# Kernel tuning notes

Measured on AMD Instinct MI355X. Metric: run time of the kernel, lower is better.

## Reference

```python
import math
import jax
import jax.numpy as jnp
from jax import lax
import numpy as np


D_MODEL = 1024
BATCH = 4
SEQ = 4096
DEPTH = 2
DEC_BATCH = 2
DEC_SEQ = 16384

GRID_W = 64
PLE_DIM = 256
D_FF = 2816
QBLK = 128
NORM_EPS = 1e-6
ROPE_THETA = 10000.0
NEG_INF = -1e30

HA = 8
Q_RANK = 256
KV_RANK = 128
NOPE_A = 64
ROPE_A = 32
V_A = 64
QK_A = NOPE_A + ROPE_A

HD = 64
DIL_PAIRS = ((128, 1), (512, 4), (2048, 16))
N_GROUPS_B = 3
HPG_B = 4
N_HEADS_B = N_GROUPS_B * HPG_B
T5_BUCKETS = 32
T5_MAX_DIST = 1024

HC = 8
KVC = 2
GC = HC // KVC

N_BRANCH = 3
A_COLS = Q_RANK + KV_RANK + ROPE_A
B_COLS = 3 * N_HEADS_B * HD
C_COLS = (HC + 2 * KVC) * HD
IN_COLS = A_COLS + B_COLS + C_COLS


def rmsnorm(x, g):
    xf = x.astype(jnp.float32)
    y = xf * lax.rsqrt(jnp.mean(xf * xf, axis=-1, keepdims=True) + NORM_EPS)
    return (y * g.astype(jnp.float32)).astype(x.dtype)


def swiglu(x, w_in, w_out):
    a, b = jnp.split(x @ w_in, 2, axis=-1)
    return (jax.nn.silu(a) * b) @ w_out


def rope(x, pos):
    half = x.shape[-1] // 2
    freqs = (ROPE_THETA ** (-np.arange(half) / half)).astype(np.float32)
    ang = pos.astype(jnp.float32)[:, None] * jnp.asarray(freqs)[None, :]
    cos = jnp.cos(ang)[:, None, :].astype(x.dtype)
    sin = jnp.sin(ang)[:, None, :].astype(x.dtype)
    x1, x2 = x[..., :half], x[..., half:]
    return jnp.concatenate([x1 * cos - x2 * sin, x1 * sin + x2 * cos], axis=-1)


def dense_attn(q, k, v, scale):
    B, S, Hk, G, dk = q.shape
    nq = S // QBLK
    qb = q.reshape(B, nq, QBLK, Hk, G, dk).transpose(1, 0, 2, 3, 4, 5)

    def one_block(qi):
        s = jnp.einsum('bqhgd,bkhd->bhgqk', qi, k).astype(jnp.float32) * scale
        p = jax.nn.softmax(s, axis=-1).astype(v.dtype)
        return jnp.einsum('bhgqk,bkhd->bqhgd', p, v)

    o = lax.map(one_block, qb)
    return o.transpose(1, 0, 2, 3, 4, 5).reshape(B, S, Hk, G, v.shape[-1])


def t5_bucket(rel):
    nb = T5_BUCKETS // 2
    max_exact = nb // 2
    n = np.abs(rel)
    large = max_exact + (np.log(np.maximum(n, 1) / max_exact) / math.log(T5_MAX_DIST / max_exact) * (nb - max_exact)).astype(np.int32)
    large = np.minimum(large, nb - 1)
    return (rel > 0).astype(np.int32) * nb + np.where(n < max_exact, n, large).astype(np.int32)


def local_attn(q, k, v, bias, R):
    N, L, H, dh = q.shape
    nb = -(-L // R)
    Lp = nb * R
    qp = jnp.pad(q, ((0, 0), (0, Lp - L), (0, 0), (0, 0))).reshape(N, nb, R, H, dh)
    kpad = ((0, 0), (R, Lp - L + R), (0, 0), (0, 0))
    kb = jnp.pad(k, kpad).reshape(N, nb + 2, R, H, dh)
    vb = jnp.pad(v, kpad).reshape(N, nb + 2, R, H, dh)
    kw = jnp.concatenate([kb[:, :-2], kb[:, 1:-1], kb[:, 2:]], axis=2)
    vw = jnp.concatenate([vb[:, :-2], vb[:, 1:-1], vb[:, 2:]], axis=2)
    qpos = np.arange(Lp).reshape(nb, R)[:, :, None]
    kpos = (np.arange(nb)[:, None] * R - R + np.arange(3 * R)[None, :])[:, None, :]
    valid = (np.abs(kpos - qpos) <= R) & (kpos >= 0) & (kpos < L)
    s = jnp.einsum('nbqhd,nbkhd->nbhqk', qp, kw).astype(jnp.float32) * (dh ** -0.5) + bias
    s = jnp.where(jnp.asarray(valid)[None, :, None], s, NEG_INF)
    lse = jax.nn.logsumexp(s, axis=-1)
    p = jnp.exp(s - lse[..., None]).astype(v.dtype)
    o = jnp.einsum('nbhqk,nbkhd->nbqhd', p, vw).reshape(N, Lp, H, dh)[:, :L]
    lse = lse.transpose(0, 1, 3, 2).reshape(N, Lp, H)[:, :L]
    return o, lse


def dilated_group(q, k, v, tab, window, dil):
    B, S, H, dh = q.shape
    R = window // (2 * dil)
    L = S // dil

    def split(t):
        return t.reshape(B, L, dil, H, dh).transpose(0, 2, 1, 3, 4).reshape(B * dil, L, H, dh)

    qi = np.arange(R)[:, None]
    kj = np.arange(3 * R)[None, :]
    bucket = t5_bucket((kj - R - qi) * dil)
    bias = jnp.transpose(tab[bucket], (2, 0, 1)).astype(jnp.float32)
    o, lse = local_attn(split(q), split(k), split(v), bias, R)
    o = o.reshape(B, dil, L, H, dh).transpose(0, 2, 1, 3, 4).reshape(B, S, H, dh)
    lse = lse.reshape(B, dil, L, H).transpose(0, 2, 1, 3).reshape(B, S, H)
    return o, lse


def mla_mixer(a_in, pos, g_cq, g_ckv, w_uq, w_ukv, g_q, g_k):
    B, S, _ = a_in.shape
    c_q = rmsnorm(a_in[..., :Q_RANK], g_cq)
    c_kv = rmsnorm(a_in[..., Q_RANK:Q_RANK + KV_RANK], g_ckv)
    k_rope = a_in[..., Q_RANK + KV_RANK:][:, :, None, :]
    q = (c_q @ w_uq).reshape(B, S, HA, QK_A)
    kv = (c_kv @ w_ukv).reshape(B, S, HA, NOPE_A + V_A)
    q_nope = rmsnorm(q[..., :NOPE_A], g_q[:NOPE_A])
    q_rope = rope(rmsnorm(q[..., NOPE_A:], g_q[NOPE_A:]), pos)
    k_nope = rmsnorm(kv[..., :NOPE_A], g_k[:NOPE_A])
    k_rope = rope(rmsnorm(k_rope, g_k[NOPE_A:]), pos)
    q = jnp.concatenate([q_nope, q_rope], axis=-1)
    k = jnp.concatenate([k_nope, jnp.broadcast_to(k_rope, (B, S, HA, ROPE_A))], axis=-1)
    v = kv[..., NOPE_A:]
    o = dense_attn(q[:, :, :, None, :], k, v, QK_A ** -0.5)
    return o.reshape(B, S, HA * V_A)


def dilated_mixer(b_in, g_q, g_k, rel_bias):
    B, S, _ = b_in.shape
    qkv = b_in.reshape(B, S, 3, N_GROUPS_B, HPG_B, HD)
    q = rmsnorm(qkv[:, :, 0], g_q)
    k = rmsnorm(qkv[:, :, 1], g_k)
    v = qkv[:, :, 2]
    outs = []
    lses = []
    for g, (window, dil) in enumerate(DIL_PAIRS):
        tab = rel_bias[:, g * HPG_B:(g + 1) * HPG_B]
        o, l = dilated_group(q[:, :, g], k[:, :, g], v[:, :, g], tab, window, dil)
        outs.append(o)
        lses.append(l)
    outs = jnp.stack(outs, axis=0)
    lses = jnp.stack(lses, axis=0)
    alpha = jax.nn.softmax(lses, axis=0).astype(outs.dtype)
    o = jnp.sum(alpha[..., None] * outs, axis=0)
    return o.reshape(B, S, HPG_B * HD)


def axial_rope(t, row_pos, col_pos):
    h = t.shape[-1] // 2
    return jnp.concatenate([rope(t[..., :h], row_pos), rope(t[..., h:], col_pos)], axis=-1)


def axial_gqa_mixer(c_in, row_pos, col_pos, g_q, g_k):
    B, S, _ = c_in.shape
    q = c_in[..., :HC * HD].reshape(B, S, HC, HD)
    k = c_in[..., HC * HD:(HC + KVC) * HD].reshape(B, S, KVC, HD)
    v = c_in[..., (HC + KVC) * HD:].reshape(B, S, KVC, HD)
    q = axial_rope(rmsnorm(q, g_q), row_pos, col_pos)
    k = axial_rope(rmsnorm(k, g_k), row_pos, col_pos)
    o = dense_attn(q.reshape(B, S, KVC, GC, HD), k, v, HD ** -0.5)
    return o.reshape(B, S, HC * HD)


def _layer(x, pe, W, i, pos, row_pos, col_pos):
    B, S, _ = x.shape
    x = x + 0.5 * swiglu(rmsnorm(x, W['g_ffn1'][i]), W['w_ffn1_in'][i], W['w_ffn1_out'][i])
    u = rmsnorm(x, W['g_mix'][i])
    proj = u @ W['w_in'][i]
    a_in = proj[..., :A_COLS]
    b_in = proj[..., A_COLS:A_COLS + B_COLS]
    c_in = proj[..., A_COLS + B_COLS:]
    o_a = mla_mixer(a_in, pos, W['g_cq'][i], W['g_ckv'][i], W['w_uq'][i], W['w_ukv'][i], W['g_qa'][i], W['g_ka'][i])
    o_b = dilated_mixer(b_in, W['g_qb'][i], W['g_kb'][i], W['rel_bias'])
    o_c = axial_gqa_mixer(c_in, row_pos, col_pos, W['g_qc'][i], W['g_kc'][i])
    gates = jax.nn.sigmoid(u @ W['w_gate'][i] + W['b_gate'][i]).reshape(B, S, N_BRANCH, D_MODEL)
    merged = (gates[:, :, 0] * (o_a @ W['w_oa'][i])
              + gates[:, :, 1] * (o_b @ W['w_ob'][i])
              + gates[:, :, 2] * (o_c @ W['w_oc'][i]))
    x = x + merged @ W['w_out'][i]
    x = x + 0.5 * swiglu(rmsnorm(x, W['g_ffn2'][i]), W['w_ffn2_in'][i], W['w_ffn2_out'][i])
    g = jax.nn.sigmoid(rmsnorm(x, W['g_ple'][i]) @ W['w_pg'][i])
    return x + g * (pe @ W['w_ple'][i])


def _trunk(x, p, W):
    S = x.shape[1]
    rows = S // GRID_W
    pos = jnp.arange(S, dtype=jnp.int32)
    row_pos = jnp.repeat(jnp.arange(rows, dtype=jnp.int32), GRID_W)
    col_pos = pos % GRID_W
    for i in range(DEPTH):
        x = _layer(x, p[i], W, i, pos, row_pos, col_pos)
    return x


def setup_inputs(seed: int = 0) -> dict:
    key = jax.random.key(seed)
    keys = jax.random.split(key, 32)
    cnt = [0]

    def nk():
        k = keys[cnt[0]]
        cnt[0] += 1
        return k

    def nrm(shape, fan_in):
        return jax.random.normal(nk(), shape, jnp.float32) * (fan_in ** -0.5)

    def gain(shape):
        return 1.0 + 0.05 * jax.random.normal(nk(), shape, jnp.float32)

    L = DEPTH
    return {
        'x_prompt': jax.random.normal(nk(), (BATCH, SEQ, D_MODEL), jnp.float32),
        'x_sample': jax.random.normal(nk(), (DEC_BATCH, DEC_SEQ, D_MODEL), jnp.float32),
        'p_prompt': jax.random.normal(nk(), (DEPTH, BATCH, SEQ, PLE_DIM), jnp.float32),
        'p_sample': jax.random.normal(nk(), (DEPTH, DEC_BATCH, DEC_SEQ, PLE_DIM), jnp.float32),
        'g_ffn1': gain((L, D_MODEL)),
        'w_ffn1_in': nrm((L, D_MODEL, 2 * D_FF), D_MODEL),
        'w_ffn1_out': nrm((L, D_FF, D_MODEL), D_FF),
        'g_mix': gain((L, D_MODEL)),
        'w_in': nrm((L, D_MODEL, IN_COLS), D_MODEL),
        'g_cq': gain((L, Q_RANK)),
        'g_ckv': gain((L, KV_RANK)),
        'w_uq': nrm((L, Q_RANK, HA * QK_A), Q_RANK),
        'w_ukv': nrm((L, KV_RANK, HA * (NOPE_A + V_A)), KV_RANK),
        'g_qa': gain((L, QK_A)),
        'g_ka': gain((L, QK_A)),
        'g_qb': gain((L, HD)),
        'g_kb': gain((L, HD)),
        'rel_bias': 0.5 * jax.random.normal(nk(), (T5_BUCKETS, N_HEADS_B), jnp.float32),
        'g_qc': gain((L, HD)),
        'g_kc': gain((L, HD)),
        'w_gate': nrm((L, D_MODEL, N_BRANCH * D_MODEL), D_MODEL),
        'b_gate': 0.1 * jax.random.normal(nk(), (L, N_BRANCH * D_MODEL), jnp.float32),
        'w_oa': nrm((L, HA * V_A, D_MODEL), HA * V_A),
        'w_ob': nrm((L, HPG_B * HD, D_MODEL), HPG_B * HD),
        'w_oc': nrm((L, HC * HD, D_MODEL), HC * HD),
        'w_out': nrm((L, D_MODEL, D_MODEL), D_MODEL),
        'g_ffn2': gain((L, D_MODEL)),
        'w_ffn2_in': nrm((L, D_MODEL, 2 * D_FF), D_MODEL),
        'w_ffn2_out': nrm((L, D_FF, D_MODEL), D_FF),
        'g_ple': gain((L, D_MODEL)),
        'w_pg': nrm((L, D_MODEL, D_MODEL), D_MODEL),
        'w_ple': nrm((L, PLE_DIM, D_MODEL), PLE_DIM),
    }


def reference(x_prompt, x_sample, p_prompt, p_sample, g_ffn1, w_ffn1_in, w_ffn1_out, g_mix, w_in,
              g_cq, g_ckv, w_uq, w_ukv, g_qa, g_ka, g_qb, g_kb, rel_bias, g_qc, g_kc,
              w_gate, b_gate, w_oa, w_ob, w_oc, w_out, g_ffn2, w_ffn2_in, w_ffn2_out,
              g_ple, w_pg, w_ple):
    W = dict(g_ffn1=g_ffn1, w_ffn1_in=w_ffn1_in, w_ffn1_out=w_ffn1_out, g_mix=g_mix, w_in=w_in,
             g_cq=g_cq, g_ckv=g_ckv, w_uq=w_uq, w_ukv=w_ukv, g_qa=g_qa, g_ka=g_ka,
             g_qb=g_qb, g_kb=g_kb, rel_bias=rel_bias, g_qc=g_qc, g_kc=g_kc,
             w_gate=w_gate, b_gate=b_gate, w_oa=w_oa, w_ob=w_ob, w_oc=w_oc, w_out=w_out,
             g_ffn2=g_ffn2, w_ffn2_in=w_ffn2_in, w_ffn2_out=w_ffn2_out,
             g_ple=g_ple, w_pg=w_pg, w_ple=w_ple)
    y_prompt = _trunk(x_prompt, p_prompt, W)
    y_sample = _trunk(x_sample, p_sample, W)
    return (y_prompt, y_sample)
```

## Files before the change

kernel.hip:

```cpp
#include <hip/hip_runtime.h>
#include <hip/hip_cooperative_groups.h>
#include <stdint.h>
#include <cstdio>
namespace cg = cooperative_groups;

typedef unsigned short bf16_t;
typedef short bf16x8 __attribute__((ext_vector_type(8)));
typedef float f32x16 __attribute__((ext_vector_type(16)));
typedef float f32x4 __attribute__((ext_vector_type(4)));
typedef float f32x2 __attribute__((ext_vector_type(2)));
typedef unsigned u32x4 __attribute__((ext_vector_type(4)));
typedef unsigned u32x2 __attribute__((ext_vector_type(2)));
typedef __bf16 bf16x2_t __attribute__((ext_vector_type(2)));
#define DI __device__ __forceinline__
#define MFMA(a, b, c) __builtin_amdgcn_mfma_f32_32x32x16_bf16((a), (b), (c), 0, 0, 0)

constexpr int TC = 16384;
constexpr int DM = 1024;
constexpr int DFF = 2816;
constexpr float EPS = 1e-6f;
constexpr float LOG2E = 1.4426950408889634f;
constexpr float LN2 = 0.6931471805599453f;
constexpr int NTHREADS = 256;

constexpr size_t W_FFN1_IN = 0;
constexpr size_t W_FFN1_OUT = W_FFN1_IN + (size_t)5632 * 1024;
constexpr size_t W_IN = W_FFN1_OUT + (size_t)1024 * 2816;
constexpr size_t W_GATE = W_IN + (size_t)3584 * 1024;
constexpr size_t W_UQ = W_GATE + (size_t)3072 * 1024;
constexpr size_t W_UKV = W_UQ + (size_t)768 * 256;
constexpr size_t W_OA = W_UKV + (size_t)1024 * 128;
constexpr size_t W_OB = W_OA + (size_t)1024 * 512;
constexpr size_t W_OC = W_OB + (size_t)1024 * 256;
constexpr size_t W_OUT = W_OC + (size_t)1024 * 512;
constexpr size_t W_FFN2_IN = W_OUT + (size_t)1024 * 1024;
constexpr size_t W_FFN2_OUT = W_FFN2_IN + (size_t)5632 * 1024;
constexpr size_t W_PG = W_FFN2_OUT + (size_t)1024 * 2816;
constexpr size_t W_PLE = W_PG + (size_t)1024 * 1024;
constexpr size_t W_LAYER = W_PLE + (size_t)1024 * 256;

constexpr size_t AL(size_t x) { return (x + 255) & ~(size_t)255; }
constexpr size_t OFF_W = 0;
constexpr size_t OFF_BAR = AL(OFF_W + 2 * W_LAYER * 2);
constexpr size_t OFF_ROPE = AL(OFF_BAR + 16384);
constexpr size_t OFF_BIAS = AL(OFF_ROPE + (size_t)16384 * 16 * 8);
constexpr size_t OFF_SS = AL(OFF_BIAS + 12 * 132 * 4);
constexpr size_t OFF_XB = AL(OFF_SS + (size_t)3 * 6 * TC * 4);
constexpr size_t OFF_XB2 = AL(OFF_XB + (size_t)TC * 1024 * 2);
constexpr size_t OFF_PEB = AL(OFF_XB2 + (size_t)TC * 1024 * 2);
constexpr size_t OFF_BIG = AL(OFF_PEB + (size_t)2 * TC * 256 * 2);
constexpr size_t OFF_ACT = OFF_BIG;
constexpr size_t OFF_CQ = OFF_BIG;
constexpr size_t OFF_CKV = AL(OFF_CQ + (size_t)TC * 256 * 2);
constexpr size_t OFF_QA = AL(OFF_CKV + (size_t)TC * 128 * 2);
constexpr size_t OFF_KA = AL(OFF_QA + (size_t)TC * 768 * 2);
constexpr size_t OFF_VTA = AL(OFF_KA + (size_t)TC * 768 * 2);
constexpr size_t OFF_QB = AL(OFF_VTA + (size_t)TC * 512 * 2);
constexpr size_t OFF_KB = AL(OFF_QB + (size_t)TC * 768 * 2);
constexpr size_t OFF_VTB = AL(OFF_KB + (size_t)TC * 768 * 2);
constexpr size_t OFF_QC = AL(OFF_VTB + (size_t)TC * 768 * 2);
constexpr size_t OFF_KC = AL(OFF_QC + (size_t)TC * 512 * 2);
constexpr size_t OFF_VTC = AL(OFF_KC + (size_t)TC * 128 * 2);
constexpr size_t OFF_OA = AL(OFF_VTC + (size_t)TC * 128 * 2);
constexpr size_t OFF_OBG = AL(OFF_OA + (size_t)TC * 512 * 2);
constexpr size_t OFF_LSE = AL(OFF_OBG + (size_t)TC * 768 * 2);
constexpr size_t OFF_OB = AL(OFF_LSE + (size_t)TC * 12 * 4);
constexpr size_t OFF_OC = AL(OFF_OB + (size_t)TC * 256 * 2);
constexpr size_t OFF_MRG = AL(OFF_OC + (size_t)TC * 512 * 2);
constexpr size_t OFF_END = AL(OFF_MRG + (size_t)TC * 1024 * 2);
static_assert(OFF_END < (size_t)500 * 1024 * 1024, "workspace too large");
static_assert(OFF_ACT + (size_t)TC * DFF * 2 <= OFF_END, "act fits");

struct Params {
  const float* in[32];
  float* out;
  char* ws;
};

constexpr int LROW = 144;
constexpr int STAGE_OP = 128 * LROW;
constexpr int STAGE = 2 * STAGE_OP;
constexpr int CLD = 132;
constexpr int OFF_RR = 2 * STAGE;
constexpr int LDS_BYTES = 2 * STAGE + 1024;
static_assert(128 * CLD * 4 <= OFF_RR, "lds");

DI int tid_() { int t = threadIdx.x; asm volatile("" : "+v"(t)); return t; }
DI unsigned pk2(float a, float b) { f32x2 v = {a, b}; bf16x2_t r = __builtin_convertvector(v, bf16x2_t); return __builtin_bit_cast(unsigned, r); }
DI bf16_t f2bf(float a) { return (bf16_t)(pk2(a, 0.f) & 0xffffu); }
DI float bf2f(bf16_t v) { return __uint_as_float(((unsigned)v) << 16); }
DI float sigmoidf_(float x) { return 1.0f / (1.0f + __expf(-x)); }

DI int map_col(int map, int n) {
  switch (map) {
    case 0: return n;
    case 1: { int t = n >> 7, w = n & 127; return w < 64 ? t * 64 + w : DFF + t * 64 + (w - 64); }
    case 2: { int slot = n >> 6, d = n & 63; if (slot < 6) return n; if (slot == 6) return d < 32 ? 384 + d : -1; if (slot < 55) return 416 + (n - 448); return -1; }
    case 3: { if (n < 512) return (n >> 6) * 96 + (n & 63); int i = n - 512; return (i >> 5) * 96 + 64 + (i & 31); }
    default: { if (n < 512) return (n >> 6) * 128 + (n & 63); int i = n - 512; return (i >> 6) * 128 + 64 + (i & 63); }
  }
}

DI void transpose_mat(const float* __restrict__ src, int ld_src, bf16_t* __restrict__ dst, int N, int K, const float* __restrict__ gain, int map, float* lds, int rot) {
  const int ntk = K >> 6, ntn = N >> 6, nt = ntk * ntn;
  const int tid = tid_(), c = tid & 63, rq = tid >> 6;
  int b0 = (int)blockIdx.x - (rot % (int)gridDim.x); if (b0 < 0) b0 += gridDim.x;
  for (int t = b0; t < nt; t += gridDim.x) {
    const int tn = t / ntk, tk = t - tn * ntk;
    const int n0 = tn << 6, k0 = tk << 6;
    const int sc = map_col(map, n0 + c);
#pragma unroll 4
    for (int r = 0; r < 16; ++r) {
      const int kk = r * 4 + rq;
      float v = 0.f;
      if (sc >= 0) { v = src[(size_t)(k0 + kk) * ld_src + sc]; if (gain) v *= gain[k0 + kk]; }
      lds[c * 65 + kk] = v;
    }
    __syncthreads();
#pragma unroll 4
    for (int r = 0; r < 16; ++r) {
      const int nn = r * 4 + rq;
      dst[(size_t)(n0 + nn) * K + k0 + c] = f2bf(lds[nn * 65 + c]);
    }
    __syncthreads();
  }
}

template <int NJ> DI void zero_acc(f32x16 (&acc)[2][NJ]) {
#pragma unroll
  for (int i = 0; i < 2; ++i)
#pragma unroll
    for (int j = 0; j < NJ; ++j)
#pragma unroll
      for (int r = 0; r < 16; ++r) acc[i][j][r] = 0.f;
}

template <int NJ> DI void gemm_mainloop(const bf16_t* __restrict__ A, int lda, const bf16_t* __restrict__ Bt, int ldb, int K, f32x16 (&acc)[2][NJ], char* lds) {
  const int tid = tid_(), lane = tid & 63, w = tid >> 6, wm = w >> 1, wn = w & 1;
  const int lr = tid >> 3, lc = tid & 7;
  const bf16_t* ap = A + (size_t)lr * lda + lc * 8;
  const bf16_t* bp = Bt + (size_t)lr * ldb + lc * 8;
  const size_t astep = (size_t)32 * lda, bstep = (size_t)32 * ldb;
  constexpr int NB = 2 * NJ;
  u32x4 ra0[4], rb0[NB], ra1[4], rb1[NB];
  const int wofs = lr * LROW + lc * 16;
  const int a_rd = (wm * 64 + (lane & 31)) * LROW + (lane >> 5) * 16;
  const int b_rd = STAGE_OP + (wn * 32 * NJ + (lane & 31)) * LROW + (lane >> 5) * 16;
#define GL1_(RA, RB, i) { RA[i] = *(const u32x4*)(ap + (i) * astep); if ((i) < NB) RB[(i) < NB ? (i) : 0] = *(const u32x4*)(bp + (i) * bstep); }
#define LS1_(RA, RB, ST, i) { char* sn_ = lds + (ST) * STAGE; *(u32x4*)(sn_ + wofs + (i) * 32 * LROW) = RA[i]; \
                              if ((i) < NB) *(u32x4*)(sn_ + STAGE_OP + wofs + (i) * 32 * LROW) = RB[(i) < NB ? (i) : 0]; }
#define RF_(ks) { fa0 = *(const bf16x8*)(st_ + a_rd + (ks) * 32); fa1 = *(const bf16x8*)(st_ + a_rd + 32 * LROW + (ks) * 32); \
      _Pragma("unroll") for (int j = 0; j < NJ; ++j) fb[j] = *(const bf16x8*)(st_ + b_rd + j * 32 * LROW + (ks) * 32); }
#define STEP_(ST, DOL, RAL, RBL, DOS, RAS, RBS) { const char* st_ = lds + (ST) * STAGE; \
    bf16x8 fa0, fa1, fb[NJ]; RF_(0); \
    _Pragma("unroll") for (int ks = 0; ks < 4; ++ks) { \
      if (DOL) GL1_(RAL, RBL, ks); \
      const bf16x8 ca0 = fa0, ca1 = fa1; bf16x8 cb[NJ]; \
      _Pragma("unroll") for (int j = 0; j < NJ; ++j) cb[j] = fb[j]; \
      if (ks < 3) RF_(ks + 1); \
      _Pragma("unroll") for (int j = 0; j < NJ; ++j) { acc[0][j] = MFMA(ca0, cb[j], acc[0][j]); acc[1][j] = MFMA(ca1, cb[j], acc[1][j]); } \
      if (DOS) LS1_(RAS, RBS, 1 - (ST), ks); \
      __builtin_amdgcn_sched_barrier(0); } \
    if (DOL) { ap += 64; bp += 64; } }
#pragma unroll
  for (int i = 0; i < 4; ++i) GL1_(ra0, rb0, i);
  ap += 64; bp += 64;
#pragma unroll
  for (int i = 0; i < 4; ++i) GL1_(ra1, rb1, i);
  ap += 64; bp += 64;
#pragma unroll
  for (int i = 0; i < 4; ++i) LS1_(ra0, rb0, 0, i);
  __syncthreads();
  const int nk = K >> 6;
  for (int kt = 0; kt < nk; kt += 2) {
    const bool l0 = (kt + 2 < nk), l1 = (kt + 3 < nk);
    STEP_(0, l0, ra0, rb0, true, ra1, rb1);
    __syncthreads();
    STEP_(1, l1, ra1, rb1, l0, ra0, rb0);
    __syncthreads();
  }
#undef GL1_
#undef LS1_
#undef STEP_
#undef RF_
}

template <int NJ> DI void acc_to_lds(const f32x16 (&acc)[2][NJ], float* cl) {
  const int tid = tid_(), lane = tid & 63, w = tid >> 6, wm = w >> 1, wn = w & 1, h = lane >> 5, c = lane & 31;
#pragma unroll
  for (int i = 0; i < 2; ++i)
#pragma unroll
    for (int j = 0; j < NJ; ++j)
#pragma unroll
      for (int r = 0; r < 16; ++r) {
        const int row = wm * 64 + i * 32 + (r & 3) + 8 * (r >> 2) + 4 * h;
        cl[row * CLD + wn * 32 * NJ + j * 32 + c] = acc[i][j][r];
      }
}

template <int NJ> DI void resid_epilogue(float* __restrict__ x, bf16_t* __restrict__ xb, float* __restrict__ ssn, int mt, int nt, const float* cl, float scale) {
  constexpr int LPR = 16 * NJ, RPP = 256 / LPR, NP = 128 / RPP;
  const int tid = tid_(), c4 = (tid & (LPR - 1)) * 4, r0 = tid / LPR;
#pragma unroll 4
  for (int it = 0; it < NP; ++it) {
    const int row = r0 + RPP * it;
    const f32x4 c = *(const f32x4*)(cl + row * CLD + c4);
    const size_t gi = (size_t)(mt * 128 + row) * DM + nt * (64 * NJ) + c4;
    f32x4 xv = *(const f32x4*)(x + gi);
    xv = xv + scale * c;
    *(f32x4*)(x + gi) = xv;
    u32x2 p; p.x = pk2(xv[0], xv[1]); p.y = pk2(xv[2], xv[3]);
    *(u32x2*)(xb + gi) = p;
    float s_ = xv[0] * xv[0] + xv[1] * xv[1] + xv[2] * xv[2] + xv[3] * xv[3];
    if (NJ == 2) s_ += __shfl_xor(s_, 16);
    s_ += __shfl_xor(s_, 8); s_ += __shfl_xor(s_, 4); s_ += __shfl_xor(s_, 2); s_ += __shfl_xor(s_, 1);
    if ((tid & (LPR - 1)) == 0) atomicAdd(ssn + mt * 128 + row, s_);
  }
}

#define XB_TMO      128
#define XB_XCNT(j)  (256  + 64 * (j))
#define XB_XSUB(j)  (1280 + 64 * (j))
#define XB_XGEN(j)  (2304 + 64 * (j))
#define XB_TOP      3328
#define XB_TOPGEN   3392
#define XCD_BAR_WORDS 3456
#define XB_SPIN_CAP (1u << 22)
#define LAS __attribute__((address_space(3)))
DI unsigned xb_ld(unsigned* p)              { return __hip_atomic_load(p, __ATOMIC_RELAXED, __HIP_MEMORY_SCOPE_AGENT); }
DI unsigned xb_add(unsigned* p, unsigned v) { return __hip_atomic_fetch_add(p, v, __ATOMIC_RELAXED, __HIP_MEMORY_SCOPE_AGENT); }
DI unsigned xb_xcc_id() { return (unsigned)__builtin_amdgcn_s_getreg((3 << 11) | 20) & 0xFu; }
#define XB_SPIN(cond, bar) do { unsigned _sp = 0; while (cond) { __builtin_amdgcn_s_sleep(1); \
    if ((++_sp & 255u) == 0u) { if (xb_ld(&(bar)[XB_TMO])) break; if (_sp > XB_SPIN_CAP) { atomicAdd(&(bar)[XB_TMO], 1u); break; } } } } while (0)
struct XcdBarrier { unsigned* bar; unsigned x; volatile LAS unsigned* st; };
DI XcdBarrier xcd_barrier_post(unsigned* bar, volatile LAS unsigned* st) {
  XcdBarrier b; b.bar = bar; b.x = xb_xcc_id(); b.st = st;
  if (threadIdx.x == 0) (void)xb_add(&bar[XB_XCNT(b.x)], 1u);
  return b;
}
DI void xcd_barrier_complete(unsigned* bar, unsigned x, unsigned& nloc, unsigned& nx) {
  const unsigned G = gridDim.x * gridDim.y * gridDim.z;
  unsigned sum, cnt, mine, sp = 0u;
  for (;;) {
    sum = 0u; cnt = 0u; mine = 0u;
#pragma unroll
    for (unsigned j = 0; j < 16; ++j) { const unsigned c = xb_ld(&bar[XB_XCNT(j)]); sum += c; cnt += (c > 0u) ? 1u : 0u; mine = (j == x) ? c : mine; }
    if (sum == G) break;
    __builtin_amdgcn_s_sleep(1);
    if ((++sp & 255u) == 0u) { if (xb_ld(&bar[XB_TMO])) break; if (sp > XB_SPIN_CAP) { atomicAdd(&bar[XB_TMO], 1u); break; } }
  }
  nloc = mine > 0u ? mine : 1u; nx = cnt > 0u ? cnt : 1u;
}
DI void xcd_barrier(const XcdBarrier& b) {
  asm volatile("s_waitcnt vmcnt(0)" ::: "memory");
  __syncthreads();
  if (threadIdx.x == 0) {
    unsigned* bar = b.bar;
    __builtin_amdgcn_s_waitcnt(0);
    unsigned nloc = b.st[0], nx = b.st[1];
    if (nloc == 0u) { xcd_barrier_complete(bar, b.x, nloc, nx); b.st[0] = nloc; b.st[1] = nx; }
    const unsigned old = xb_add(&bar[XB_XSUB(b.x)], 1u);
    const unsigned gen = old / nloc;
    if (old + 1u == (gen + 1u) * nloc) {
      __builtin_amdgcn_fence(__ATOMIC_RELEASE, "agent");
      asm volatile("s_waitcnt vmcnt(0)" ::: "memory");
      const unsigned og = xb_add(&bar[XB_TOP], 1u);
      const unsigned tg = og / nx;
      if (og + 1u == (tg + 1u) * nx) xb_add(&bar[XB_TOPGEN], 1u);
      else XB_SPIN(xb_ld(&bar[XB_TOPGEN]) == tg, bar);
      __builtin_amdgcn_fence(__ATOMIC_ACQUIRE, "agent");
      xb_add(&bar[XB_XGEN(b.x)], 1u);
      asm volatile("s_waitcnt vmcnt(0)" ::: "memory");
    } else {
      XB_SPIN(xb_ld(&bar[XB_XGEN(b.x)]) == gen, bar);
      __builtin_amdgcn_fence(__ATOMIC_ACQUIRE, "agent");
      asm volatile("s_waitcnt vmcnt(0)" ::: "memory");
    }
  }
  __syncthreads();
}

struct Ctx {
  const Params* p;
  int chunk, layer;
  int S, sshift;
  float* x;
  const float* xin;
  const float* pe0; size_t pe_ls;
  char* ws;
  char* lds;
};
DI bf16_t* wsb(const Ctx& c, size_t off) { return (bf16_t*)(c.ws + off); }
DI float* ss_site(const Ctx& c, int layer, int site) { return (float*)(c.ws + OFF_SS) + ((size_t)layer * 6 + site) * TC; }
DI const bf16_t* wgt(const Ctx& c, size_t off) { return (const bf16_t*)(c.ws + OFF_W) + (size_t)c.layer * W_LAYER + off; }
DI const float* inl(const Ctx& c, int idx, size_t per_layer) { return c.p->in[idx] + (size_t)c.layer * per_layer; }

DI void phase_ffn_in(const Ctx& c, const bf16_t* A, size_t woff, int site) {
  const bf16_t* Bt = wgt(c, woff);
  bf16_t* act = wsb(c, OFF_ACT);
  const float* ss = ss_site(c, c.layer, site);
  float* cl = (float*)c.lds; float* rr = (float*)(c.lds + OFF_RR);
  const int tid = tid_();
  const int xcd_ = blockIdx.x & 7, slot_ = blockIdx.x >> 3, nslot_ = gridDim.x >> 3;
  for (int j_ = slot_; j_ < 16 * 44; j_ += nslot_) {
    const int mt = xcd_ * 16 + (j_ & 15), nt = j_ >> 4;
    f32x16 acc[2][2]; zero_acc<2>(acc);
    gemm_mainloop<2>(A + (size_t)mt * 128 * DM, DM, Bt + (size_t)nt * 128 * DM, DM, DM, acc, c.lds);
    acc_to_lds<2>(acc, cl);
    if (tid < 128) rr[tid] = rsqrtf(ss[mt * 128 + tid] * (1.0f / DM) + EPS);
    __syncthreads();
    const int c4 = (tid & 15) * 4, r0 = tid >> 4;
#pragma unroll 2
    for (int it = 0; it < 8; ++it) {
      const int row = r0 + 16 * it;
      const float r = rr[row];
      const f32x4 a = *(const f32x4*)(cl + row * CLD + c4);
      const f32x4 b = *(const f32x4*)(cl + row * CLD + 64 + c4);
      float o[4];
#pragma unroll
      for (int e = 0; e < 4; ++e) { const float av = a[e] * r, bv = b[e] * r; o[e] = av * sigmoidf_(av) * bv; }
      u32x2 pq; pq.x = pk2(o[0], o[1]); pq.y = pk2(o[2], o[3]);
      *(u32x2*)(act + (size_t)(mt * 128 + row) * DFF + nt * 64 + c4) = pq;
    }
    __syncthreads();
  }
}

DI void phase_resid_gemm(const Ctx& c, const bf16_t* A, int K, size_t woff, float scale, float* ssn) {
  const bf16_t* Bt = wgt(c, woff);
  bf16_t* xb = wsb(c, OFF_XB);
  float* cl = (float*)c.lds;
  const int xcd_ = blockIdx.x & 7, slot_ = blockIdx.x >> 3, nslot_ = gridDim.x >> 3;
  for (int j_ = slot_; j_ < 16 * 8; j_ += nslot_) {
    const int mt = xcd_ * 16 + (j_ & 15), nt = j_ >> 4;
    f32x16 acc[2][2]; zero_acc<2>(acc);
    gemm_mainloop<2>(A + (size_t)mt * 128 * K, K, Bt + (size_t)nt * 128 * K, K, K, acc, c.lds);
    acc_to_lds<2>(acc, cl);
    __syncthreads();
    resid_epilogue<2>(c.x, xb, ssn, mt, nt, cl, scale);
    __syncthreads();
  }
}

DI void load_slot(const float* cl, int row, int col0, float (&v)[64]) {
#pragma unroll
  for (int q = 0; q < 16; ++q) { const f32x4 t = *(const f32x4*)(cl + row * CLD + col0 + q * 4); v[4 * q] = t[0]; v[4 * q + 1] = t[1]; v[4 * q + 2] = t[2]; v[4 * q + 3] = t[3]; }
}
template <int N> DI void store_bf16(bf16_t* dst, const float* v) {
#pragma unroll
  for (int q = 0; q < N / 8; ++q) { u32x4 p; p.x = pk2(v[8 * q], v[8 * q + 1]); p.y = pk2(v[8 * q + 2], v[8 * q + 3]); p.z = pk2(v[8 * q + 4], v[8 * q + 5]); p.w = pk2(v[8 * q + 6], v[8 * q + 7]); *(u32x4*)(dst + 8 * q) = p; }
}
template <int N> DI void rmsnorm_inplace(float* v, const float* __restrict__ g) {
  float s = 0.f;
#pragma unroll
  for (int i = 0; i < N; ++i) s += v[i] * v[i];
  const float r = rsqrtf(s * (1.0f / N) + EPS);
#pragma unroll
  for (int i = 0; i < N; ++i) v[i] = v[i] * r * g[i];
}
DI void rope32(float* v, const f32x2* __restrict__ tab  ) {
#pragma unroll
  for (int i = 0; i < 16; ++i) { const f32x2 cs = tab[i]; const float x1 = v[i], x2 = v[i + 16]; v[i] = x1 * cs.x - x2 * cs.y; v[i + 16] = x1 * cs.y + x2 * cs.x; }
}
DI void vt_write(const float* cl, const float* rr, int col0, int u, bf16_t* dst_row  , int dsh, int L, int pos0) {
  const int d = u & 63, th = u >> 6;
  float v[64];
#pragma unroll
  for (int i = 0; i < 64; ++i) v[i] = cl[(th * 64 + i) * CLD + col0 + d] * rr[th * 64 + i];
  const int p0 = pos0 + th * 64;
  if (dsh == 0) {
    store_bf16<64>(dst_row + p0, v);
  } else if (dsh == 2) {
#pragma unroll
    for (int rr_ = 0; rr_ < 4; ++rr_) {
      float t[16];
#pragma unroll
      for (int a = 0; a < 16; ++a) t[a] = v[4 * a + rr_];
      store_bf16<16>(dst_row + rr_ * L + (p0 >> 2), t);
    }
  } else {
#pragma unroll
    for (int rr_ = 0; rr_ < 16; ++rr_) {
      u32x2 p; p.x = pk2(v[rr_], v[16 + rr_]); p.y = pk2(v[32 + rr_], v[48 + rr_]);
      *(u32x2*)(dst_row + rr_ * L + (p0 >> 4)) = p;
    }
  }
}

DI void phase_proj(const Ctx& c) {
  const bf16_t* A = wsb(c, OFF_XB);
  const bf16_t* Bt = wgt(c, W_IN);
  const float* ss = ss_site(c, c.layer, 1);
  float* ss_cq = ss_site(c, c.layer, 4);
  float* ss_ckv = ss_site(c, c.layer, 5);
  float* cl = (float*)c.lds; float* rr = (float*)(c.lds + OFF_RR);
  const f32x2* rope = (const f32x2*)(c.ws + OFF_ROPE);
  const int tid0 = tid_();
  const int S = c.S, sshift = c.sshift;
  const int xcd_ = blockIdx.x & 7, slot_ = blockIdx.x >> 3, nslot_ = gridDim.x >> 3;
  for (int j_ = slot_; j_ < 16 * 28; j_ += nslot_) {
    const int mt = xcd_ * 16 + (j_ & 15), nt = j_ >> 4;
    f32x16 acc[2][2]; zero_acc<2>(acc);
    gemm_mainloop<2>(A + (size_t)mt * 128 * DM, DM, Bt + (size_t)nt * 128 * DM, DM, DM, acc, c.lds);
    acc_to_lds<2>(acc, cl);
    const int tid = tid_(), half = __builtin_amdgcn_readfirstlane(tid >> 7), u = tid & 127;
    if (tid < 128) rr[tid] = rsqrtf(ss[mt * 128 + tid] * (1.0f / DM) + EPS);
    __syncthreads();
    const int slot = nt * 2 + half, col0 = half * 64;
    const int tl0 = mt * 128, seq = tl0 >> sshift, pos0 = tl0 & (S - 1);
    const bool is_vb = (slot >= 31 && slot < 43), is_vc = (slot == 53 || slot == 54);
    if (is_vb) {
      const int hb = slot - 31, dsh = 2 * (hb >> 2);
      bf16_t* dst = wsb(c, OFF_VTB) + ((size_t)(seq * 12 + hb) * 64 + (u & 63)) * S;
      vt_write(cl, rr, col0, u, dst, dsh, S >> dsh, pos0);
    } else if (is_vc) {
      const int hv = slot - 53;
      bf16_t* dst = wsb(c, OFF_VTC) + ((size_t)(seq * 2 + hv) * 64 + (u & 63)) * S;
      vt_write(cl, rr, col0, u, dst, 0, S, pos0);
    } else if (slot < 55) {
      const int row = u, tl = tl0 + row, pos = pos0 + row;
      const float r = rr[row];
      float v[64];
      load_slot(cl, row, col0, v);
#pragma unroll
      for (int i = 0; i < 64; ++i) v[i] *= r;
      if (slot < 6) {
        float s = 0.f;
#pragma unroll
        for (int i = 0; i < 64; ++i) s += v[i] * v[i];
        if (slot < 4) { store_bf16<64>(wsb(c, OFF_CQ) + (size_t)tl * 256 + slot * 64, v); atomicAdd(ss_cq + tl, s); }
        else { store_bf16<64>(wsb(c, OFF_CKV) + (size_t)tl * 128 + (slot - 4) * 64, v); atomicAdd(ss_ckv + tl, s); }
      } else if (slot == 6) {
        rmsnorm_inplace<32>(v, inl(c, 14, 96) + 64);
        rope32(v, rope + (size_t)pos * 16);
        bf16_t* dst = wsb(c, OFF_KA) + ((size_t)(seq * 8) * S + pos) * 96 + 64;
#pragma unroll
        for (int hh = 0; hh < 8; ++hh) store_bf16<32>(dst + (size_t)hh * S * 96, v);
      } else if (slot < 31) {
        const bool isq = slot < 19;
        const int hb = isq ? slot - 7 : slot - 19, dsh = 2 * (hb >> 2), L = S >> dsh;
        rmsnorm_inplace<64>(v, inl(c, isq ? 15 : 16, 64));
        const int srow = (pos & ((1 << dsh) - 1)) * L + (pos >> dsh);
        bf16_t* dst = wsb(c, isq ? OFF_QB : OFF_KB) + ((size_t)(seq * 12 + hb) * S + srow) * 64;
        store_bf16<64>(dst, v);
      } else {
        const bool isq = slot < 51;
        rmsnorm_inplace<64>(v, inl(c, isq ? 18 : 19, 64));
        bf16_t* dst = isq ? wsb(c, OFF_QC) + ((size_t)(seq * 8 + (slot - 43)) * S + pos) * 64
                          : wsb(c, OFF_KC) + ((size_t)(seq * 2 + (slot - 51)) * S + pos) * 64;
        asm volatile("" ::: "memory");
        rope32(v, rope + (size_t)(pos >> 6) * 16);
        store_bf16<32>(dst, v);
        asm volatile("" ::: "memory");
        rope32(v + 32, rope + (size_t)(pos & 63) * 16);
        store_bf16<32>(dst + 32, v + 32);
      }
    }
    __syncthreads();
  }
}

DI void phase_mlaup(const Ctx& c) {
  const float* ss_cq = ss_site(c, c.layer, 4);
  const float* ss_ckv = ss_site(c, c.layer, 5);
  float* cl = (float*)c.lds; float* rr = (float*)(c.lds + OFF_RR);
  const f32x2* rope = (const f32x2*)(c.ws + OFF_ROPE);
  const int tid0 = tid_();
  const int S = c.S, sshift = c.sshift;
  const int xcd_ = blockIdx.x & 7, slot_ = blockIdx.x >> 3, nslot_ = gridDim.x >> 3;
  for (int j_ = slot_; j_ < 16 * 14; j_ += nslot_) {
    const int mt = xcd_ * 16 + (j_ & 15), nt = j_ >> 4;
    const bool isq = nt < 6;
    f32x16 acc[2][2]; zero_acc<2>(acc);
    if (isq) gemm_mainloop<2>(wsb(c, OFF_CQ) + (size_t)mt * 128 * 256, 256, wgt(c, W_UQ) + (size_t)nt * 128 * 256, 256, 256, acc, c.lds);
    else gemm_mainloop<2>(wsb(c, OFF_CKV) + (size_t)mt * 128 * 128, 128, wgt(c, W_UKV) + (size_t)(nt - 6) * 128 * 128, 128, 128, acc, c.lds);
    acc_to_lds<2>(acc, cl);
    const int tid = tid_(), half = __builtin_amdgcn_readfirstlane(tid >> 7), u = tid & 127;
    if (tid < 128) rr[tid] = isq ? rsqrtf(ss_cq[mt * 128 + tid] * (1.0f / 256) + EPS) : rsqrtf(ss_ckv[mt * 128 + tid] * (1.0f / 128) + EPS);
    __syncthreads();
    const int col0 = half * 64;
    const int tl0 = mt * 128, seq = tl0 >> sshift, pos0 = tl0 & (S - 1);
    if (!isq && nt >= 10) {
      const int hv = (nt - 10) * 2 + half;
      bf16_t* dst = wsb(c, OFF_VTA) + ((size_t)(seq * 8 + hv) * 64 + (u & 63)) * S;
      vt_write(cl, rr, col0, u, dst, 0, S, pos0);
    } else {
      const int row = u, pos = pos0 + row;
      const float r = rr[row];
      float v[64];
      load_slot(cl, row, col0, v);
#pragma unroll
      for (int i = 0; i < 64; ++i) v[i] *= r;
      if (isq && nt < 4) {
        const int hh = nt * 2 + half;
        rmsnorm_inplace<64>(v, inl(c, 13, 96));
        store_bf16<64>(wsb(c, OFF_QA) + ((size_t)(seq * 8 + hh) * S + pos) * 96, v);
      } else if (isq) {
        const int h0 = ((nt - 4) * 2 + half) * 2;
        rmsnorm_inplace<32>(v, inl(c, 13, 96) + 64);
        rmsnorm_inplace<32>(v + 32, inl(c, 13, 96) + 64);
        rope32(v, rope + (size_t)pos * 16);
        rope32(v + 32, rope + (size_t)pos * 16);
        store_bf16<32>(wsb(c, OFF_QA) + ((size_t)(seq * 8 + h0) * S + pos) * 96 + 64, v);
        store_bf16<32>(wsb(c, OFF_QA) + ((size_t)(seq * 8 + h0 + 1) * S + pos) * 96 + 64, v + 32);
      } else {
        const int hh = (nt - 6) * 2 + half;
        rmsnorm_inplace<64>(v, inl(c, 14, 96));
        store_bf16<64>(wsb(c, OFF_KA) + ((size_t)(seq * 8 + hh) * S + pos) * 96, v);
      }
    }
    __syncthreads();
  }
}

template <int DQK, bool BAND, int QT>
DI void attn_item(const bf16_t* __restrict__ Q, const bf16_t* __restrict__ Kp, const bf16_t* __restrict__ Vt, int ldv,
                  int kbeg, int kend, int q0, const float* bias_g, float scale_log2,
                  bf16_t* __restrict__ out, size_t out_rs, float* __restrict__ lse, int lse_rs, char* lds) {
  constexpr int KROW = DQK * 2 + 16;
  constexpr int KST = 64 * KROW, VST = 64 * LROW, ST = KST + VST;
  constexpr int NKS = DQK / 16;
  constexpr int KV4 = DQK / 8;
  constexpr int NKL = (64 * KV4) / 256;
  constexpr int WQ = 32 * QT;
  const int tid = tid_(), lane = tid & 63, w = tid >> 6, h = lane >> 5, ql = lane & 31;
  float* bias_l = (float*)(lds + 2 * ST);
  if (BAND) { if (tid < 129) bias_l[tid] = bias_g[tid]; }
  bf16x8 qf[QT][NKS];
#pragma unroll
  for (int qt = 0; qt < QT; ++qt)
#pragma unroll
    for (int ks = 0; ks < NKS; ++ks) qf[qt][ks] = *(const bf16x8*)(Q + (size_t)(w * WQ + qt * 32 + ql) * DQK + ks * 16 + h * 8);
  f32x16 o[2][QT];
#pragma unroll
  for (int a = 0; a < 2; ++a)
#pragma unroll
    for (int b = 0; b < QT; ++b)
#pragma unroll
      for (int r = 0; r < 16; ++r) o[a][b][r] = 0.f;
  float m[QT], l[QT];
#pragma unroll
  for (int qt = 0; qt < QT; ++qt) { m[qt] = -1e30f; l[qt] = 0.f; }
  u32x4 rk[NKL], rv[2];
  const int vrow0 = tid >> 3, vch = tid & 7;
  auto gload = [&](int kt) {
#pragma unroll
    for (int i = 0; i < NKL; ++i) { const int idx = tid + i * 256, kr = idx / KV4, kc = idx - kr * KV4; rk[i] = *(const u32x4*)(Kp + (size_t)(kt + kr) * DQK + kc * 8); }
#pragma unroll
    for (int i = 0; i < 2; ++i) rv[i] = *(const u32x4*)(Vt + (size_t)(vrow0 + 32 * i) * ldv + kt + vch * 8);
  };
  auto lstore = [&](char* st) {
#pragma unroll
    for (int i = 0; i < NKL; ++i) { const int idx = tid + i * 256, kr = idx / KV4, kc = idx - kr * KV4; *(u32x4*)(st + kr * KROW + kc * 16) = rk[i]; }
#pragma unroll
    for (int i = 0; i < 2; ++i) *(u32x4*)(st + KST + (vrow0 + 32 * i) * LROW + vch * 16) = rv[i];
  };
  gload(kbeg);
  lstore(lds);
  __syncthreads();
  const int pr = (ql & ~12) | ((ql & 4) << 1) | ((ql & 8) >> 1);
  const int k_rd = pr * KROW + h * 16;
  const int v_rd = KST + ql * LROW + h * 16;
  const int qw0 = q0 + w * WQ;
  int it = 0;
  for (int kt = kbeg; kt < kend; kt += 64, ++it) {
    const char* st = lds + (it & 1) * ST;
    const bool more = (kt + 64 < kend);
    if (more) gload(kt + 64);
    bool need = true;
    if (BAND) need = (kt + 63 >= qw0 - 64) && (kt <= qw0 + WQ - 1 + 64);
    if (need) {
      f32x16 s[2][QT];
#pragma unroll
      for (int a = 0; a < 2; ++a)
#pragma unroll
        for (int b = 0; b < QT; ++b)
#pragma unroll
          for (int r = 0; r < 16; ++r) s[a][b][r] = 0.f;
#pragma unroll
      for (int ks = 0; ks < NKS; ++ks) {
        const bf16x8 k0 = *(const bf16x8*)(st + k_rd + ks * 32);
        const bf16x8 k1 = *(const bf16x8*)(st + k_rd + 32 * KROW + ks * 32);
#pragma unroll
        for (int qt = 0; qt < QT; ++qt) {
          s[0][qt] = MFMA(k0, qf[qt][ks], s[0][qt]);
          s[1][qt] = MFMA(k1, qf[qt][ks], s[1][qt]);
        }
      }
      bf16x8 pf[QT][4];
#pragma unroll
      for (int qt = 0; qt < QT; ++qt) {
        float mx = -1e30f;
#pragma unroll
        for (int a = 0; a < 2; ++a)
#pragma unroll
          for (int r = 0; r < 16; ++r) {
            float v = s[a][qt][r] * scale_log2;
            if (BAND) {
              const int kidx = kt + 32 * a + (r & 7) + 8 * h + 16 * (r >> 3);
              const int rel = kidx - (qw0 + qt * 32 + ql);
              const bool ok = (rel >= -64) && (rel <= 64);
              const int bi = ok ? rel + 64 : 0;
              v = ok ? v + bias_l[bi] : -1e30f;
            }
            s[a][qt][r] = v;
            mx = fmaxf(mx, v);
          }
        mx = fmaxf(mx, __shfl_xor(mx, 32));
        const float mn = fmaxf(m[qt], mx);
        const float alpha = __builtin_amdgcn_exp2f(m[qt] - mn);
        m[qt] = mn;
        float ls = 0.f;
#pragma unroll
        for (int a = 0; a < 2; ++a) {
#pragma unroll
          for (int r = 0; r < 16; ++r) { const float pv = __builtin_amdgcn_exp2f(s[a][qt][r] - mn); s[a][qt][r] = pv; ls += pv; }
#pragma unroll
          for (int s2 = 0; s2 < 2; ++s2) {
            u32x4 pk;
            pk.x = pk2(s[a][qt][8 * s2 + 0], s[a][qt][8 * s2 + 1]);
            pk.y = pk2(s[a][qt][8 * s2 + 2], s[a][qt][8 * s2 + 3]);
            pk.z = pk2(s[a][qt][8 * s2 + 4], s[a][qt][8 * s2 + 5]);
            pk.w = pk2(s[a][qt][8 * s2 + 6], s[a][qt][8 * s2 + 7]);
            pf[qt][a * 2 + s2] = __builtin_bit_cast(bf16x8, pk);
          }
        }
        l[qt] = l[qt] * alpha + ls;
#pragma unroll
        for (int r = 0; r < 16; ++r) { o[0][qt][r] *= alpha; o[1][qt][r] *= alpha; }
      }
#pragma unroll
      for (int ks = 0; ks < 4; ++ks) {
        const bf16x8 v0 = *(const bf16x8*)(st + v_rd + ks * 32);
        const bf16x8 v1 = *(const bf16x8*)(st + v_rd + 32 * LROW + ks * 32);
#pragma unroll
        for (int qt = 0; qt < QT; ++qt) {
          o[0][qt] = MFMA(v0, pf[qt][ks], o[0][qt]);
          o[1][qt] = MFMA(v1, pf[qt][ks], o[1][qt]);
        }
      }
    }
    if (more) lstore(lds + ((it + 1) & 1) * ST);
    __syncthreads();
  }
#pragma unroll
  for (int qt = 0; qt < QT; ++qt) {
    const float lt = l[qt] + __shfl_xor(l[qt], 32);
    const float inv = 1.0f / lt;
    const int qi = w * WQ + qt * 32 + ql;
    bf16_t* orow = out + (size_t)qi * out_rs;
#pragma unroll
    for (int dt = 0; dt < 2; ++dt)
#pragma unroll
      for (int g = 0; g < 4; ++g) {
        u32x2 p; p.x = pk2(o[dt][qt][4 * g] * inv, o[dt][qt][4 * g + 1] * inv); p.y = pk2(o[dt][qt][4 * g + 2] * inv, o[dt][qt][4 * g + 3] * inv);
        *(u32x2*)(orow + dt * 32 + 8 * g + 4 * h) = p;
      }
    if (BAND) { if (h == 0) lse[(size_t)qi * lse_rs] = m[qt] * LN2 + __logf(lt); }
  }
}

constexpr int AQT = 1;
constexpr int QBLK = 128 * AQT;
DI void phase_attn(const Ctx& c) {
  const int S = c.S, nseq = TC / S, nqb = S / QBLK;
  const int n_mla = nseq * 8 * nqb, n_gqa = n_mla, n_dil = nseq * 12 * nqb;
  const float* bias = (const float*)(c.ws + OFF_BIAS);
  for (int item = blockIdx.x; item < n_mla + n_gqa + n_dil; item += gridDim.x) {
    if (item < n_mla) {
      const int hh = item & 7, rest = item >> 3, seq = rest / nqb, qb = rest - seq * nqb;
      const size_t hs = (size_t)(seq * 8 + hh) * S;
      attn_item<96, false, AQT>(wsb(c, OFF_QA) + (hs + qb * QBLK) * 96, wsb(c, OFF_KA) + hs * 96, wsb(c, OFF_VTA) + hs * 64, S,
                           0, S, 0, nullptr, 0.10206207261596577f * LOG2E,
                           wsb(c, OFF_OA) + ((size_t)seq * S + qb * QBLK) * 512 + hh * 64, 512, nullptr, 0, c.lds);
    } else if (item < n_mla + n_gqa) {
      const int i2 = item - n_mla;
      const int hq = i2 & 7, rest = i2 >> 3, seq = rest / nqb, qb = rest - seq * nqb;
      const size_t hs = (size_t)(seq * 8 + hq) * S, ks = (size_t)(seq * 2 + (hq >> 2)) * S;
      attn_item<64, false, AQT>(wsb(c, OFF_QC) + (hs + qb * QBLK) * 64, wsb(c, OFF_KC) + ks * 64, wsb(c, OFF_VTC) + ks * 64, S,
                           0, S, 0, nullptr, 0.125f * LOG2E,
                           wsb(c, OFF_OC) + ((size_t)seq * S + qb * QBLK) * 512 + hq * 64, 512, nullptr, 0, c.lds);
    } else {
      const int i2 = item - n_mla - n_gqa;
      const int hb = i2 % 12, rest = i2 / 12, seq = rest / nqb, blk = rest - seq * nqb;
      const int dsh = 2 * (hb >> 2), L = S >> dsh, dil = 1 << dsh;
      const int srow0 = blk * QBLK, rr = srow0 / L, l0 = srow0 - rr * L;
      const size_t hs = (size_t)(seq * 12 + hb) * S;
      int kb = l0 - 64; if (kb < 0) kb = 0;
      int ke = l0 + QBLK + 64; if (ke > L) ke = L;
      const size_t tok0 = (size_t)seq * S + (size_t)l0 * dil + rr;
      attn_item<64, true, AQT>(wsb(c, OFF_QB) + (hs + srow0) * 64, wsb(c, OFF_KB) + (hs + (size_t)rr * L) * 64, wsb(c, OFF_VTB) + hs * 64 + (size_t)rr * L, S,
                          kb, ke, l0, bias + hb * 132, 0.125f * LOG2E,
                          wsb(c, OFF_OBG) + tok0 * 768 + hb * 64, (size_t)dil * 768, (float*)(c.ws + OFF_LSE) + tok0 * 12 + hb, dil * 12, c.lds);
    }
    __syncthreads();
  }
}

DI void phase_combine(const Ctx& c) {
  const bf16_t* obg = wsb(c, OFF_OBG);
  const float* lse = (const float*)(c.ws + OFF_LSE);
  bf16_t* ob = wsb(c, OFF_OB);
  const int total = TC * 4 * 8;
  for (int idx = blockIdx.x * NTHREADS + tid_(); idx < total; idx += gridDim.x * NTHREADS) {
    const int d8 = idx & 7, j = (idx >> 3) & 3, tl = idx >> 5;
    const float l0 = lse[tl * 12 + j], l1 = lse[tl * 12 + 4 + j], l2 = lse[tl * 12 + 8 + j];
    const float mx = fmaxf(l0, fmaxf(l1, l2));
    float w0 = __expf(l0 - mx), w1 = __expf(l1 - mx), w2 = __expf(l2 - mx);
    const float inv = 1.0f / (w0 + w1 + w2);
    w0 *= inv; w1 *= inv; w2 *= inv;
    const u32x4 a = *(const u32x4*)(obg + (size_t)tl * 768 + j * 64 + d8 * 8);
    const u32x4 b = *(const u32x4*)(obg + (size_t)tl * 768 + (4 + j) * 64 + d8 * 8);
    const u32x4 d = *(const u32x4*)(obg + (size_t)tl * 768 + (8 + j) * 64 + d8 * 8);
    u32x4 r;
#pragma unroll
    for (int e = 0; e < 4; ++e) {
      const float lo = w0 * __uint_as_float(a[e] << 16) + w1 * __uint_as_float(b[e] << 16) + w2 * __uint_as_float(d[e] << 16);
      const float hi = w0 * __uint_as_float(a[e] & 0xffff0000u) + w1 * __uint_as_float(b[e] & 0xffff0000u) + w2 * __uint_as_float(d[e] & 0xffff0000u);
      r[e] = pk2(lo, hi);
    }
    *(u32x4*)(ob + (size_t)tl * 256 + j * 64 + d8 * 8) = r;
  }
}

DI void phase_merge(const Ctx& c) {
  const bf16_t* xb = wsb(c, OFF_XB);
  const float* ss = ss_site(c, c.layer, 1);
  const float* bgate = inl(c, 21, 3072);
  bf16_t* mrg = wsb(c, OFF_MRG);
  float* cl = (float*)c.lds; float* rr = (float*)(c.lds + OFF_RR);
  const int tid = tid_(), lane = tid & 63, w = tid >> 6, wm = w >> 1, wn = w & 1, h = lane >> 5, cc = lane & 31;
  const int xcd_ = blockIdx.x & 7, slot_ = blockIdx.x >> 3, nslot_ = gridDim.x >> 3;
  for (int j_ = slot_; j_ < 16 * 16; j_ += nslot_) {
    const int mt = xcd_ * 16 + (j_ & 15), nt = j_ >> 4;
    __syncthreads();
    if (tid < 128) rr[tid] = rsqrtf(ss[mt * 128 + tid] * (1.0f / DM) + EPS);
    f32x16 macc[2][1]; zero_acc<1>(macc);
#pragma unroll 1
    for (int k = 0; k < 3; ++k) {
      f32x16 gacc[2][1]; zero_acc<1>(gacc);
      gemm_mainloop<1>(xb + (size_t)mt * 128 * DM, DM, wgt(c, W_GATE) + (size_t)(k * 1024 + nt * 64) * DM, DM, DM, gacc, c.lds);
      const float bv = bgate[k * 1024 + nt * 64 + wn * 32 + cc];
#pragma unroll
      for (int i = 0; i < 2; ++i)
#pragma unroll
        for (int r = 0; r < 16; ++r) {
          const float rv = rr[wm * 64 + i * 32 + (r & 3) + 8 * (r >> 2) + 4 * h];
          gacc[i][0][r] = sigmoidf_(gacc[i][0][r] * rv + bv);
        }
      f32x16 acc[2][1]; zero_acc<1>(acc);
      const int Kk = (k == 1) ? 256 : 512;
      const bf16_t* Ao = wsb(c, k == 0 ? OFF_OA : (k == 1 ? OFF_OB : OFF_OC));
      const bf16_t* Wo = wgt(c, k == 0 ? W_OA : (k == 1 ? W_OB : W_OC));
      gemm_mainloop<1>(Ao + (size_t)mt * 128 * Kk, Kk, Wo + (size_t)nt * 64 * Kk, Kk, Kk, acc, c.lds);
#pragma unroll
      for (int i = 0; i < 2; ++i)
#pragma unroll
        for (int r = 0; r < 16; ++r) macc[i][0][r] += gacc[i][0][r] * acc[i][0][r];
    }
    acc_to_lds<1>(macc, cl);
    __syncthreads();
    const int c4 = (tid & 15) * 4, r0 = tid >> 4;
#pragma unroll 4
    for (int it = 0; it < 8; ++it) {
      const int row = r0 + 16 * it;
      const f32x4 v = *(const f32x4*)(cl + row * CLD + c4);
      u32x2 p; p.x = pk2(v[0], v[1]); p.y = pk2(v[2], v[3]);
      *(u32x2*)(mrg + (size_t)(mt * 128 + row) * DM + nt * 64 + c4) = p;
    }
    __syncthreads();
  }
}

DI void phase_ple(const Ctx& c) {
  const bf16_t* xb = wsb(c, OFF_XB);
  const float* ss = ss_site(c, c.layer, 3);
  float* ssn = ss_site(c, c.layer + 1, 0);
  const bf16_t* peb = wsb(c, OFF_PEB) + (size_t)c.layer * TC * 256;
  float* cl = (float*)c.lds; float* rr = (float*)(c.lds + OFF_RR);
  const int tid = tid_(), lane = tid & 63, w = tid >> 6, wm = w >> 1, h = lane >> 5;
  const int xcd_ = blockIdx.x & 7, slot_ = blockIdx.x >> 3, nslot_ = gridDim.x >> 3;
  for (int j_ = slot_; j_ < 16 * 16; j_ += nslot_) {
    const int mt = xcd_ * 16 + (j_ & 15), nt = j_ >> 4;
    if (tid < 128) rr[tid] = rsqrtf(ss[mt * 128 + tid] * (1.0f / DM) + EPS);
    f32x16 g[2][1]; zero_acc<1>(g);
    gemm_mainloop<1>(xb + (size_t)mt * 128 * DM, DM, wgt(c, W_PG) + (size_t)nt * 64 * DM, DM, DM, g, c.lds);
#pragma unroll
    for (int i = 0; i < 2; ++i)
#pragma unroll
      for (int r = 0; r < 16; ++r) {
        const float rv = rr[wm * 64 + i * 32 + (r & 3) + 8 * (r >> 2) + 4 * h];
        g[i][0][r] = sigmoidf_(g[i][0][r] * rv);
      }
    f32x16 acc[2][1]; zero_acc<1>(acc);
    gemm_mainloop<1>(peb + (size_t)mt * 128 * 256, 256, wgt(c, W_PLE) + (size_t)nt * 64 * 256, 256, 256, acc, c.lds);
#pragma unroll
    for (int i = 0; i < 2; ++i)
#pragma unroll
      for (int r = 0; r < 16; ++r) acc[i][0][r] *= g[i][0][r];
    acc_to_lds<1>(acc, cl);
    __syncthreads();
    resid_epilogue<1>(c.x, wsb(c, OFF_XB2), ssn, mt, nt, cl, 1.0f);
    __syncthreads();
  }
}

DI void phase_prologue(const Params& p, char* lds) {
  float* tl = (float*)lds;
  bf16_t* W = (bf16_t*)(p.ws + OFF_W);
  int rot = 0;
  for (int L = 0; L < 2; ++L) {
    bf16_t* wl = W + (size_t)L * W_LAYER;
    transpose_mat(p.in[5] + (size_t)L * 1024 * 5632, 5632, wl + W_FFN1_IN, 5632, 1024, p.in[4] + L * 1024, 1, tl, rot); rot += 88 * 16;
    transpose_mat(p.in[6] + (size_t)L * 2816 * 1024, 1024, wl + W_FFN1_OUT, 1024, 2816, nullptr, 0, tl, rot); rot += 16 * 44;
    transpose_mat(p.in[8] + (size_t)L * 1024 * 3488, 3488, wl + W_IN, 3584, 1024, p.in[7] + L * 1024, 2, tl, rot); rot += 56 * 16;
    transpose_mat(p.in[20] + (size_t)L * 1024 * 3072, 3072, wl + W_GATE, 3072, 1024, p.in[7] + L * 1024, 0, tl, rot); rot += 48 * 16;
    transpose_mat(p.in[11] + (size_t)L * 256 * 768, 768, wl + W_UQ, 768, 256, p.in[9] + L * 256, 3, tl, rot); rot += 12 * 4;
    transpose_mat(p.in[12] + (size_t)L * 128 * 1024, 1024, wl + W_UKV, 1024, 128, p.in[10] + L * 128, 4, tl, rot); rot += 16 * 2;
    transpose_mat(p.in[22] + (size_t)L * 512 * 1024, 1024, wl + W_OA, 1024, 512, nullptr, 0, tl, rot); rot += 16 * 8;
    transpose_mat(p.in[23] + (size_t)L * 256 * 1024, 1024, wl + W_OB, 1024, 256, nullptr, 0, tl, rot); rot += 16 * 4;
    transpose_mat(p.in[24] + (size_t)L * 512 * 1024, 1024, wl + W_OC, 1024, 512, nullptr, 0, tl, rot); rot += 16 * 8;
    transpose_mat(p.in[25] + (size_t)L * 1024 * 1024, 1024, wl + W_OUT, 1024, 1024, nullptr, 0, tl, rot); rot += 16 * 16;
    transpose_mat(p.in[27] + (size_t)L * 1024 * 5632, 5632, wl + W_FFN2_IN, 5632, 1024, p.in[26] + L * 1024, 1, tl, rot); rot += 88 * 16;
    transpose_mat(p.in[28] + (size_t)L * 2816 * 1024, 1024, wl + W_FFN2_OUT, 1024, 2816, nullptr, 0, tl, rot); rot += 16 * 44;
    transpose_mat(p.in[30] + (size_t)L * 1024 * 1024, 1024, wl + W_PG, 1024, 1024, p.in[29] + L * 1024, 0, tl, rot); rot += 16 * 16;
    transpose_mat(p.in[31] + (size_t)L * 256 * 1024, 1024, wl + W_PLE, 1024, 256, nullptr, 0, tl, rot); rot += 16 * 4;
  }
  const int gtid = blockIdx.x * NTHREADS + tid_(), gn = gridDim.x * NTHREADS;
  f32x2* rope = (f32x2*)(p.ws + OFF_ROPE);
  for (int idx = gtid; idx < 16384 * 16; idx += gn) {
    const int pos = idx >> 4, i = idx & 15;
    const float freq = (float)pow(10000.0, -(double)i / 16.0);
    const float ang = (float)pos * freq;
    f32x2 cs; cs.x = (float)cos((double)ang); cs.y = (float)sin((double)ang);
    rope[idx] = cs;
  }
  float* bias = (float*)(p.ws + OFF_BIAS);
  for (int idx = gtid; idx < 12 * 129; idx += gn) {
    const int hb = idx / 129, jj = idx - hb * 129;
    const int dil = 1 << (2 * (hb >> 2));
    const int rel = (jj - 64) * dil;
    const int n = rel < 0 ? -rel : rel;
    int b;
    if (n < 8) b = n;
    else { int lg = 8 + (int)(log((double)n / 8.0) / log(128.0) * 8.0); if (lg > 15) lg = 15; b = lg; }
    if (rel > 0) b += 16;
    bias[hb * 132 + jj] = p.in[17][b * 12 + hb] * LOG2E;
  }
}

DI void phase_init(const Ctx& c) {
  const int tid = tid_(), lane = tid & 63;
  const int gw = blockIdx.x * 4 + (tid >> 6), nw = gridDim.x * 4;
  bf16_t* xb = wsb(c, OFF_XB);
  float* ss0 = ss_site(c, 0, 0);
  for (int row = gw; row < TC; row += nw) {
    float s = 0.f;
#pragma unroll
    for (int i = 0; i < 4; ++i) {
      const size_t gi = (size_t)row * DM + i * 256 + lane * 4;
      const f32x4 v = *(const f32x4*)(c.xin + gi);
      *(f32x4*)(c.x + gi) = v;
      u32x2 p; p.x = pk2(v[0], v[1]); p.y = pk2(v[2], v[3]);
      *(u32x2*)(xb + gi) = p;
      s += v[0] * v[0] + v[1] * v[1] + v[2] * v[2] + v[3] * v[3];
    }
#pragma unroll
    for (int o = 32; o >= 1; o >>= 1) s += __shfl_xor(s, o);
    if (lane == 0) ss0[row] = s;
  }
  const int gtid = blockIdx.x * NTHREADS + tid, gn = gridDim.x * NTHREADS;
  float* ssall = (float*)(c.ws + OFF_SS);
  for (int idx = gtid + TC; idx < 3 * 6 * TC; idx += gn) ssall[idx] = 0.f;
  bf16_t* peb = wsb(c, OFF_PEB);
  for (int idx = gtid; idx < 2 * TC * 64; idx += gn) {
    const int L = idx / (TC * 64), r = idx - L * (TC * 64);
    const f32x4 v = *(const f32x4*)(c.pe0 + (size_t)L * c.pe_ls + (size_t)r * 4);
    u32x2 p; p.x = pk2(v[0], v[1]); p.y = pk2(v[2], v[3]);
    *(u32x2*)(peb + (size_t)idx * 4) = p;
  }
}

#ifndef ONLY
#define ONLY -1
#endif
#define PH(n) (ONLY < 0 || ONLY == (n))
#ifndef DUP
#define DUP -1
#endif
#if DUP == 200
#define GSYNC() do { xcd_barrier(xb); xcd_barrier(xb); } while (0)
#else
#define GSYNC() xcd_barrier(xb)
#endif
#define REP(n) for (int rep_ = 0; rep_ < ((DUP == (n) || (DUP == 100 && ((n) == 2 || (n) == 10))) ? 2 : 1); ++rep_)
__global__ void __launch_bounds__(NTHREADS, 2) mega_kernel(Params p) {
  extern __shared__ __attribute__((aligned(16))) char lds[];
  cg::grid_group grid = cg::this_grid();
  volatile LAS unsigned* xst = (volatile LAS unsigned*)(lds + OFF_RR + 512);
  if (threadIdx.x == 0) { xst[0] = 0u; xst[1] = 0u; }
  __syncthreads();
  const XcdBarrier xb = xcd_barrier_post((unsigned*)(p.ws + OFF_BAR), xst);
  REP(0) { if (PH(0)) phase_prologue(p, lds); grid.sync(); }
  for (int chunk = 0; chunk < 3; ++chunk) {
    Ctx c;
    c.p = &p; c.chunk = chunk; c.layer = 0; c.ws = p.ws; c.lds = lds;
    c.S = chunk == 0 ? 4096 : 16384; c.sshift = chunk == 0 ? 12 : 14;
    c.x = p.out + (size_t)chunk * TC * DM;
    c.xin = chunk == 0 ? p.in[0] : p.in[1] + (size_t)(chunk - 1) * TC * DM;
    c.pe0 = chunk == 0 ? p.in[2] : p.in[3] + (size_t)(chunk - 1) * TC * 256;
    c.pe_ls = chunk == 0 ? (size_t)TC * 256 : (size_t)2 * TC * 256;
    REP(1) { if (PH(1)) phase_init(c); GSYNC(); }
#pragma unroll 1
    for (int layer = 0; layer < 2; ++layer) {
      c.layer = layer;
      REP(2) { if (PH(2)) phase_ffn_in(c, wsb(c, layer == 0 ? OFF_XB : OFF_XB2), W_FFN1_IN, 0); GSYNC(); }
      REP(3) { if (PH(3)) phase_resid_gemm(c, wsb(c, OFF_ACT), DFF, W_FFN1_OUT, 0.5f, ss_site(c, layer, 1)); GSYNC(); }
      REP(4) { if (PH(4)) phase_proj(c); GSYNC(); }
      REP(5) { if (PH(5)) phase_mlaup(c); GSYNC(); }
      REP(6) { if (PH(6)) phase_attn(c); GSYNC(); }
      REP(7) { if (PH(7)) phase_combine(c); GSYNC(); }
      REP(8) { if (PH(8)) phase_merge(c); GSYNC(); }
      REP(9) { if (PH(9)) phase_resid_gemm(c, wsb(c, OFF_MRG), DM, W_OUT, 1.0f, ss_site(c, layer, 2)); GSYNC(); }
      REP(10) { if (PH(10)) phase_ffn_in(c, wsb(c, OFF_XB), W_FFN2_IN, 2); GSYNC(); }
      REP(11) { if (PH(11)) phase_resid_gemm(c, wsb(c, OFF_ACT), DFF, W_FFN2_OUT, 0.5f, ss_site(c, layer, 3)); GSYNC(); }
      REP(12) { if (PH(12)) phase_ple(c); GSYNC(); }
    }
  }
}

extern "C" void kernel_launch(void* const* d_in, const int* in_sizes, int n_in, void* d_out, int out_size, void* d_ws, size_t ws_size, hipStream_t stream) {
  static int grid_blocks = 0;
  if (!grid_blocks) {
    int dev = 0, cus = 0, per_cu = 0;
    hipGetDevice(&dev);
    hipDeviceGetAttribute(&cus, hipDeviceAttributeMultiprocessorCount, dev);
    hipFuncSetAttribute((const void*)mega_kernel, hipFuncAttributeMaxDynamicSharedMemorySize, LDS_BYTES);
    hipOccupancyMaxActiveBlocksPerMultiprocessor(&per_cu, mega_kernel, NTHREADS, LDS_BYTES);
    if (per_cu > 2) per_cu = 2;
    if (per_cu < 1) per_cu = 1;
    grid_blocks = cus * per_cu;
  }
  Params p{};
  for (int i = 0; i < 32; ++i) p.in[i] = (const float*)d_in[i];
  p.out = (float*)d_out;
  p.ws = (char*)d_ws;
  hipMemsetAsync((char*)d_ws + OFF_BAR, 0, 16384, stream);
  void* args[] = {&p};
  hipError_t e = hipLaunchCooperativeKernel((const void*)mega_kernel, dim3(grid_blocks), dim3(NTHREADS), args, LDS_BYTES, stream);
  if (e != hipSuccess) fprintf(stderr, "cooperative launch failed: %s (grid %d)\n", hipGetErrorString(e), grid_blocks);
}
```

Baseline: 18.10 ms.

## Pad GEMM and attention buffer row strides, add lazy softmax rescaling

Adds a 64-element pad to the leading dimension of every bf16 activation, weight and V-transposed buffer so row strides are no longer powers of two. This is meant to reduce channel/bank conflicts in global memory when many blocks stream rows at the same time. Separately, the attention inner loop now skips rescaling the running max, sum and output unless the new max exceeds the old one by a threshold, and folds the scale into an fma before exp2. The padding enlarges the workspace, and the lazy rescale relies on fp32 headroom for the bounded exponent growth.

New measurement: 17.40 ms. -3.8%, faster.

```diff
diff --git a/kernel.hip b/kernel.hip
--- a/kernel.hip
+++ b/kernel.hip
@@ -22,22 +22,26 @@
 constexpr float LOG2E = 1.4426950408889634f;
 constexpr float LN2 = 0.6931471805599453f;
 constexpr int NTHREADS = 256;
+constexpr int PADK = 64;
+constexpr int LDX = DM + PADK;
+constexpr int LDACT = DFF + PADK;
+constexpr int LDCQ = 256 + PADK, LDCKV = 128 + PADK, LDO = 512 + PADK, LDOB = 256 + PADK, LDPE = 256 + PADK;
 
 constexpr size_t W_FFN1_IN = 0;
-constexpr size_t W_FFN1_OUT = W_FFN1_IN + (size_t)5632 * 1024;
-constexpr size_t W_IN = W_FFN1_OUT + (size_t)1024 * 2816;
-constexpr size_t W_GATE = W_IN + (size_t)3584 * 1024;
-constexpr size_t W_UQ = W_GATE + (size_t)3072 * 1024;
-constexpr size_t W_UKV = W_UQ + (size_t)768 * 256;
-constexpr size_t W_OA = W_UKV + (size_t)1024 * 128;
-constexpr size_t W_OB = W_OA + (size_t)1024 * 512;
-constexpr size_t W_OC = W_OB + (size_t)1024 * 256;
-constexpr size_t W_OUT = W_OC + (size_t)1024 * 512;
-constexpr size_t W_FFN2_IN = W_OUT + (size_t)1024 * 1024;
-constexpr size_t W_FFN2_OUT = W_FFN2_IN + (size_t)5632 * 1024;
-constexpr size_t W_PG = W_FFN2_OUT + (size_t)1024 * 2816;
-constexpr size_t W_PLE = W_PG + (size_t)1024 * 1024;
-constexpr size_t W_LAYER = W_PLE + (size_t)1024 * 256;
+constexpr size_t W_FFN1_OUT = W_FFN1_IN + (size_t)5632 * LDX;
+constexpr size_t W_IN = W_FFN1_OUT + (size_t)1024 * LDACT;
+constexpr size_t W_GATE = W_IN + (size_t)3584 * LDX;
+constexpr size_t W_UQ = W_GATE + (size_t)3072 * LDX;
+constexpr size_t W_UKV = W_UQ + (size_t)768 * LDCQ;
+constexpr size_t W_OA = W_UKV + (size_t)1024 * LDCKV;
+constexpr size_t W_OB = W_OA + (size_t)1024 * LDO;
+constexpr size_t W_OC = W_OB + (size_t)1024 * LDOB;
+constexpr size_t W_OUT = W_OC + (size_t)1024 * LDO;
+constexpr size_t W_FFN2_IN = W_OUT + (size_t)1024 * LDX;
+constexpr size_t W_FFN2_OUT = W_FFN2_IN + (size_t)5632 * LDX;
+constexpr size_t W_PG = W_FFN2_OUT + (size_t)1024 * LDACT;
+constexpr size_t W_PLE = W_PG + (size_t)1024 * LDX;
+constexpr size_t W_LAYER = W_PLE + (size_t)1024 * LDPE;
 
 constexpr size_t AL(size_t x) { return (x + 255) & ~(size_t)255; }
 constexpr size_t OFF_W = 0;
@@ -46,30 +50,30 @@
 constexpr size_t OFF_BIAS = AL(OFF_ROPE + (size_t)16384 * 16 * 8);
 constexpr size_t OFF_SS = AL(OFF_BIAS + 12 * 132 * 4);
 constexpr size_t OFF_XB = AL(OFF_SS + (size_t)3 * 6 * TC * 4);
-constexpr size_t OFF_XB2 = AL(OFF_XB + (size_t)TC * 1024 * 2);
-constexpr size_t OFF_PEB = AL(OFF_XB2 + (size_t)TC * 1024 * 2);
-constexpr size_t OFF_BIG = AL(OFF_PEB + (size_t)2 * TC * 256 * 2);
+constexpr size_t OFF_XB2 = AL(OFF_XB + (size_t)TC * LDX * 2);
+constexpr size_t OFF_PEB = AL(OFF_XB2 + (size_t)TC * LDX * 2);
+constexpr size_t OFF_BIG = AL(OFF_PEB + (size_t)2 * TC * LDPE * 2);
 constexpr size_t OFF_ACT = OFF_BIG;
 constexpr size_t OFF_CQ = OFF_BIG;
-constexpr size_t OFF_CKV = AL(OFF_CQ + (size_t)TC * 256 * 2);
-constexpr size_t OFF_QA = AL(OFF_CKV + (size_t)TC * 128 * 2);
+constexpr size_t OFF_CKV = AL(OFF_CQ + (size_t)TC * LDCQ * 2);
+constexpr size_t OFF_QA = AL(OFF_CKV + (size_t)TC * LDCKV * 2);
 constexpr size_t OFF_KA = AL(OFF_QA + (size_t)TC * 768 * 2);
 constexpr size_t OFF_VTA = AL(OFF_KA + (size_t)TC * 768 * 2);
-constexpr size_t OFF_QB = AL(OFF_VTA + (size_t)TC * 512 * 2);
+constexpr size_t OFF_QB = AL(OFF_VTA + (size_t)(TC + 256) * 512 * 2);
 constexpr size_t OFF_KB = AL(OFF_QB + (size_t)TC * 768 * 2);
 constexpr size_t OFF_VTB = AL(OFF_KB + (size_t)TC * 768 * 2);
-constexpr size_t OFF_QC = AL(OFF_VTB + (size_t)TC * 768 * 2);
+constexpr size_t OFF_QC = AL(OFF_VTB + (size_t)(TC + 256) * 768 * 2);
 constexpr size_t OFF_KC = AL(OFF_QC + (size_t)TC * 512 * 2);
 constexpr size_t OFF_VTC = AL(OFF_KC + (size_t)TC * 128 * 2);
-constexpr size_t OFF_OA = AL(OFF_VTC + (size_t)TC * 128 * 2);
-constexpr size_t OFF_OBG = AL(OFF_OA + (size_t)TC * 512 * 2);
+constexpr size_t OFF_OA = AL(OFF_VTC + (size_t)(TC + 256) * 128 * 2);
+constexpr size_t OFF_OBG = AL(OFF_OA + (size_t)TC * LDO * 2);
 constexpr size_t OFF_LSE = AL(OFF_OBG + (size_t)TC * 768 * 2);
 constexpr size_t OFF_OB = AL(OFF_LSE + (size_t)TC * 12 * 4);
-constexpr size_t OFF_OC = AL(OFF_OB + (size_t)TC * 256 * 2);
-constexpr size_t OFF_MRG = AL(OFF_OC + (size_t)TC * 512 * 2);
-constexpr size_t OFF_END = AL(OFF_MRG + (size_t)TC * 1024 * 2);
-static_assert(OFF_END < (size_t)500 * 1024 * 1024, "workspace too large");
-static_assert(OFF_ACT + (size_t)TC * DFF * 2 <= OFF_END, "act fits");
+constexpr size_t OFF_OC = AL(OFF_OB + (size_t)TC * LDOB * 2);
+constexpr size_t OFF_MRG = AL(OFF_OC + (size_t)TC * LDO * 2);
+constexpr size_t OFF_END = AL(OFF_MRG + (size_t)TC * LDX * 2);
+static_assert(OFF_END < (size_t)508 * 1024 * 1024, "workspace too large");
+static_assert(OFF_ACT + (size_t)TC * LDACT * 2 <= OFF_END, "act fits");
 
 struct Params {
   const float* in[32];
@@ -120,7 +124,7 @@
 #pragma unroll 4
     for (int r = 0; r < 16; ++r) {
       const int nn = r * 4 + rq;
-      dst[(size_t)(n0 + nn) * K + k0 + c] = f2bf(lds[nn * 65 + c]);
+      dst[(size_t)(n0 + nn) * (K + PADK) + k0 + c] = f2bf(lds[nn * 65 + c]);
     }
     __syncthreads();
   }
@@ -210,7 +214,7 @@
     xv = xv + scale * c;
     *(f32x4*)(x + gi) = xv;
     u32x2 p; p.x = pk2(xv[0], xv[1]); p.y = pk2(xv[2], xv[3]);
-    *(u32x2*)(xb + gi) = p;
+    *(u32x2*)(xb + (size_t)(mt * 128 + row) * LDX + nt * (64 * NJ) + c4) = p;
     float s_ = xv[0] * xv[0] + xv[1] * xv[1] + xv[2] * xv[2] + xv[3] * xv[3];
     if (NJ == 2) s_ += __shfl_xor(s_, 16);
     s_ += __shfl_xor(s_, 8); s_ += __shfl_xor(s_, 4); s_ += __shfl_xor(s_, 2); s_ += __shfl_xor(s_, 1);
@@ -305,7 +309,7 @@
   for (int j_ = slot_; j_ < 16 * 44; j_ += nslot_) {
     const int mt = xcd_ * 16 + (j_ & 15), nt = j_ >> 4;
     f32x16 acc[2][2]; zero_acc<2>(acc);
-    gemm_mainloop<2>(A + (size_t)mt * 128 * DM, DM, Bt + (size_t)nt * 128 * DM, DM, DM, acc, c.lds);
+    gemm_mainloop<2>(A + (size_t)mt * 128 * LDX, LDX, Bt + (size_t)nt * 128 * LDX, LDX, DM, acc, c.lds);
     acc_to_lds<2>(acc, cl);
     if (tid < 128) rr[tid] = rsqrtf(ss[mt * 128 + tid] * (1.0f / DM) + EPS);
     __syncthreads();
@@ -320,7 +324,7 @@
 #pragma unroll
       for (int e = 0; e < 4; ++e) { const float av = a[e] * r, bv = b[e] * r; o[e] = av * sigmoidf_(av) * bv; }
       u32x2 pq; pq.x = pk2(o[0], o[1]); pq.y = pk2(o[2], o[3]);
-      *(u32x2*)(act + (size_t)(mt * 128 + row) * DFF + nt * 64 + c4) = pq;
+      *(u32x2*)(act + (size_t)(mt * 128 + row) * LDACT + nt * 64 + c4) = pq;
     }
     __syncthreads();
   }
@@ -334,7 +338,7 @@
   for (int j_ = slot_; j_ < 16 * 8; j_ += nslot_) {
     const int mt = xcd_ * 16 + (j_ & 15), nt = j_ >> 4;
     f32x16 acc[2][2]; zero_acc<2>(acc);
-    gemm_mainloop<2>(A + (size_t)mt * 128 * K, K, Bt + (size_t)nt * 128 * K, K, K, acc, c.lds);
+    gemm_mainloop<2>(A + (size_t)mt * 128 * (K + PADK), K + PADK, Bt + (size_t)nt * 128 * (K + PADK), K + PADK, K, acc, c.lds);
     acc_to_lds<2>(acc, cl);
     __syncthreads();
     resid_epilogue<2>(c.x, xb, ssn, mt, nt, cl, scale);
@@ -401,7 +405,7 @@
   for (int j_ = slot_; j_ < 16 * 28; j_ += nslot_) {
     const int mt = xcd_ * 16 + (j_ & 15), nt = j_ >> 4;
     f32x16 acc[2][2]; zero_acc<2>(acc);
-    gemm_mainloop<2>(A + (size_t)mt * 128 * DM, DM, Bt + (size_t)nt * 128 * DM, DM, DM, acc, c.lds);
+    gemm_mainloop<2>(A + (size_t)mt * 128 * LDX, LDX, Bt + (size_t)nt * 128 * LDX, LDX, DM, acc, c.lds);
     acc_to_lds<2>(acc, cl);
     const int tid = tid_(), half = __builtin_amdgcn_readfirstlane(tid >> 7), u = tid & 127;
     if (tid < 128) rr[tid] = rsqrtf(ss[mt * 128 + tid] * (1.0f / DM) + EPS);
@@ -411,11 +415,11 @@
     const bool is_vb = (slot >= 31 && slot < 43), is_vc = (slot == 53 || slot == 54);
     if (is_vb) {
       const int hb = slot - 31, dsh = 2 * (hb >> 2);
-      bf16_t* dst = wsb(c, OFF_VTB) + ((size_t)(seq * 12 + hb) * 64 + (u & 63)) * S;
+      bf16_t* dst = wsb(c, OFF_VTB) + ((size_t)(seq * 12 + hb) * 64 + (u & 63)) * (S + 64);
       vt_write(cl, rr, col0, u, dst, dsh, S >> dsh, pos0);
     } else if (is_vc) {
       const int hv = slot - 53;
-      bf16_t* dst = wsb(c, OFF_VTC) + ((size_t)(seq * 2 + hv) * 64 + (u & 63)) * S;
+      bf16_t* dst = wsb(c, OFF_VTC) + ((size_t)(seq * 2 + hv) * 64 + (u & 63)) * (S + 64);
       vt_write(cl, rr, col0, u, dst, 0, S, pos0);
     } else if (slot < 55) {
       const int row = u, tl = tl0 + row, pos = pos0 + row;
@@ -428,8 +432,8 @@
         float s = 0.f;
 #pragma unroll
         for (int i = 0; i < 64; ++i) s += v[i] * v[i];
-        if (slot < 4) { store_bf16<64>(wsb(c, OFF_CQ) + (size_t)tl * 256 + slot * 64, v); atomicAdd(ss_cq + tl, s); }
-        else { store_bf16<64>(wsb(c, OFF_CKV) + (size_t)tl * 128 + (slot - 4) * 64, v); atomicAdd(ss_ckv + tl, s); }
+        if (slot < 4) { store_bf16<64>(wsb(c, OFF_CQ) + (size_t)tl * LDCQ + slot * 64, v); atomicAdd(ss_cq + tl, s); }
+        else { store_bf16<64>(wsb(c, OFF_CKV) + (size_t)tl * LDCKV + (slot - 4) * 64, v); atomicAdd(ss_ckv + tl, s); }
       } else if (slot == 6) {
         rmsnorm_inplace<32>(v, inl(c, 14, 96) + 64);
         rope32(v, rope + (size_t)pos * 16);
@@ -472,8 +476,8 @@
     const int mt = xcd_ * 16 + (j_ & 15), nt = j_ >> 4;
     const bool isq = nt < 6;
     f32x16 acc[2][2]; zero_acc<2>(acc);
-    if (isq) gemm_mainloop<2>(wsb(c, OFF_CQ) + (size_t)mt * 128 * 256, 256, wgt(c, W_UQ) + (size_t)nt * 128 * 256, 256, 256, acc, c.lds);
-    else gemm_mainloop<2>(wsb(c, OFF_CKV) + (size_t)mt * 128 * 128, 128, wgt(c, W_UKV) + (size_t)(nt - 6) * 128 * 128, 128, 128, acc, c.lds);
+    if (isq) gemm_mainloop<2>(wsb(c, OFF_CQ) + (size_t)mt * 128 * LDCQ, LDCQ, wgt(c, W_UQ) + (size_t)nt * 128 * LDCQ, LDCQ, 256, acc, c.lds);
+    else gemm_mainloop<2>(wsb(c, OFF_CKV) + (size_t)mt * 128 * LDCKV, LDCKV, wgt(c, W_UKV) + (size_t)(nt - 6) * 128 * LDCKV, LDCKV, 128, acc, c.lds);
     acc_to_lds<2>(acc, cl);
     const int tid = tid_(), half = __builtin_amdgcn_readfirstlane(tid >> 7), u = tid & 127;
     if (tid < 128) rr[tid] = isq ? rsqrtf(ss_cq[mt * 128 + tid] * (1.0f / 256) + EPS) : rsqrtf(ss_ckv[mt * 128 + tid] * (1.0f / 128) + EPS);
@@ -482,7 +486,7 @@
     const int tl0 = mt * 128, seq = tl0 >> sshift, pos0 = tl0 & (S - 1);
     if (!isq && nt >= 10) {
       const int hv = (nt - 10) * 2 + half;
-      bf16_t* dst = wsb(c, OFF_VTA) + ((size_t)(seq * 8 + hv) * 64 + (u & 63)) * S;
+      bf16_t* dst = wsb(c, OFF_VTA) + ((size_t)(seq * 8 + hv) * 64 + (u & 63)) * (S + 64);
       vt_write(cl, rr, col0, u, dst, 0, S, pos0);
     } else {
       const int row = u, pos = pos0 + row;
@@ -588,33 +592,42 @@
         }
       }
       bf16x8 pf[QT][4];
+      const float cc = BAND ? 1.0f : scale_log2;
+      const float th = BAND ? 8.0f : 8.0f / scale_log2;
 #pragma unroll
       for (int qt = 0; qt < QT; ++qt) {
-        float mx = -1e30f;
-#pragma unroll
-        for (int a = 0; a < 2; ++a)
-#pragma unroll
-          for (int r = 0; r < 16; ++r) {
-            float v = s[a][qt][r] * scale_log2;
-            if (BAND) {
+        if (BAND) {
+#pragma unroll
+          for (int a = 0; a < 2; ++a)
+#pragma unroll
+            for (int r = 0; r < 16; ++r) {
               const int kidx = kt + 32 * a + (r & 7) + 8 * h + 16 * (r >> 3);
               const int rel = kidx - (qw0 + qt * 32 + ql);
               const bool ok = (rel >= -64) && (rel <= 64);
               const int bi = ok ? rel + 64 : 0;
-              v = ok ? v + bias_l[bi] : -1e30f;
+              s[a][qt][r] = ok ? fmaf(s[a][qt][r], scale_log2, bias_l[bi]) : -1e30f;
             }
-            s[a][qt][r] = v;
-            mx = fmaxf(mx, v);
-          }
+        }
+        float mx = s[0][qt][0];
+#pragma unroll
+        for (int r = 1; r < 16; ++r) mx = fmaxf(mx, s[0][qt][r]);
+#pragma unroll
+        for (int r = 0; r < 16; ++r) mx = fmaxf(mx, s[1][qt][r]);
         mx = fmaxf(mx, __shfl_xor(mx, 32));
-        const float mn = fmaxf(m[qt], mx);
-        const float alpha = __builtin_amdgcn_exp2f(m[qt] - mn);
-        m[qt] = mn;
+        if (__builtin_amdgcn_ballot_w64(mx > m[qt] + th) != 0) {
+          const float mn = fmaxf(m[qt], mx);
+          const float alpha = __builtin_amdgcn_exp2f((m[qt] - mn) * cc);
+          m[qt] = mn;
+          l[qt] *= alpha;
+#pragma unroll
+          for (int r = 0; r < 16; ++r) { o[0][qt][r] *= alpha; o[1][qt][r] *= alpha; }
+        }
+        const float mc = -m[qt] * cc;
         float ls = 0.f;
 #pragma unroll
         for (int a = 0; a < 2; ++a) {
 #pragma unroll
-          for (int r = 0; r < 16; ++r) { const float pv = __builtin_amdgcn_exp2f(s[a][qt][r] - mn); s[a][qt][r] = pv; ls += pv; }
+          for (int r = 0; r < 16; ++r) { const float pv = __builtin_amdgcn_exp2f(fmaf(s[a][qt][r], cc, mc)); s[a][qt][r] = pv; ls += pv; }
 #pragma unroll
           for (int s2 = 0; s2 < 2; ++s2) {
             u32x4 pk;
@@ -625,9 +638,7 @@
             pf[qt][a * 2 + s2] = __builtin_bit_cast(bf16x8, pk);
           }
         }
-        l[qt] = l[qt] * alpha + ls;
-#pragma unroll
-        for (int r = 0; r < 16; ++r) { o[0][qt][r] *= alpha; o[1][qt][r] *= alpha; }
+        l[qt] += ls;
       }
 #pragma unroll
       for (int ks = 0; ks < 4; ++ks) {
@@ -670,16 +681,16 @@
     if (item < n_mla) {
       const int hh = item & 7, rest = item >> 3, seq = rest / nqb, qb = rest - seq * nqb;
       const size_t hs = (size_t)(seq * 8 + hh) * S;
-      attn_item<96, false, AQT>(wsb(c, OFF_QA) + (hs + qb * QBLK) * 96, wsb(c, OFF_KA) + hs * 96, wsb(c, OFF_VTA) + hs * 64, S,
+      attn_item<96, false, AQT>(wsb(c, OFF_QA) + (hs + qb * QBLK) * 96, wsb(c, OFF_KA) + hs * 96, wsb(c, OFF_VTA) + (size_t)(seq * 8 + hh) * 64 * (S + 64), S + 64,
                            0, S, 0, nullptr, 0.10206207261596577f * LOG2E,
-                           wsb(c, OFF_OA) + ((size_t)seq * S + qb * QBLK) * 512 + hh * 64, 512, nullptr, 0, c.lds);
+                           wsb(c, OFF_OA) + ((size_t)seq * S + qb * QBLK) * LDO + hh * 64, LDO, nullptr, 0, c.lds);
     } else if (item < n_mla + n_gqa) {
       const int i2 = item - n_mla;
       const int hq = i2 & 7, rest = i2 >> 3, seq = rest / nqb, qb = rest - seq * nqb;
       const size_t hs = (size_t)(seq * 8 + hq) * S, ks = (size_t)(seq * 2 + (hq >> 2)) * S;
-      attn_item<64, false, AQT>(wsb(c, OFF_QC) + (hs + qb * QBLK) * 64, wsb(c, OFF_KC) + ks * 64, wsb(c, OFF_VTC) + ks * 64, S,
+      attn_item<64, false, AQT>(wsb(c, OFF_QC) + (hs + qb * QBLK) * 64, wsb(c, OFF_KC) + ks * 64, wsb(c, OFF_VTC) + (size_t)(seq * 2 + (hq >> 2)) * 64 * (S + 64), S + 64,
                            0, S, 0, nullptr, 0.125f * LOG2E,
-                           wsb(c, OFF_OC) + ((size_t)seq * S + qb * QBLK) * 512 + hq * 64, 512, nullptr, 0, c.lds);
+                           wsb(c, OFF_OC) + ((size_t)seq * S + qb * QBLK) * LDO + hq * 64, LDO, nullptr, 0, c.lds);
     } else {
       const int i2 = item - n_mla - n_gqa;
       const int hb = i2 % 12, rest = i2 / 12, seq = rest / nqb, blk = rest - seq * nqb;
@@ -689,7 +700,7 @@
       int kb = l0 - 64; if (kb < 0) kb = 0;
       int ke = l0 + QBLK + 64; if (ke > L) ke = L;
       const size_t tok0 = (size_t)seq * S + (size_t)l0 * dil + rr;
-      attn_item<64, true, AQT>(wsb(c, OFF_QB) + (hs + srow0) * 64, wsb(c, OFF_KB) + (hs + (size_t)rr * L) * 64, wsb(c, OFF_VTB) + hs * 64 + (size_t)rr * L, S,
+      attn_item<64, true, AQT>(wsb(c, OFF_QB) + (hs + srow0) * 64, wsb(c, OFF_KB) + (hs + (size_t)rr * L) * 64, wsb(c, OFF_VTB) + (size_t)(seq * 12 + hb) * 64 * (S + 64) + (size_t)rr * L, S + 64,
                           kb, ke, l0, bias + hb * 132, 0.125f * LOG2E,
                           wsb(c, OFF_OBG) + tok0 * 768 + hb * 64, (size_t)dil * 768, (float*)(c.ws + OFF_LSE) + tok0 * 12 + hb, dil * 12, c.lds);
     }
@@ -719,7 +730,7 @@
       const float hi = w0 * __uint_as_float(a[e] & 0xffff0000u) + w1 * __uint_as_float(b[e] & 0xffff0000u) + w2 * __uint_as_float(d[e] & 0xffff0000u);
       r[e] = pk2(lo, hi);
     }
-    *(u32x4*)(ob + (size_t)tl * 256 + j * 64 + d8 * 8) = r;
+    *(u32x4*)(ob + (size_t)tl * LDOB + j * 64 + d8 * 8) = r;
   }
 }
 
@@ -739,7 +750,7 @@
 #pragma unroll 1
     for (int k = 0; k < 3; ++k) {
       f32x16 gacc[2][1]; zero_acc<1>(gacc);
-      gemm_mainloop<1>(xb + (size_t)mt * 128 * DM, DM, wgt(c, W_GATE) + (size_t)(k * 1024 + nt * 64) * DM, DM, DM, gacc, c.lds);
+      gemm_mainloop<1>(xb + (size_t)mt * 128 * LDX, LDX, wgt(c, W_GATE) + (size_t)(k * 1024 + nt * 64) * LDX, LDX, DM, gacc, c.lds);
       const float bv = bgate[k * 1024 + nt * 64 + wn * 32 + cc];
 #pragma unroll
       for (int i = 0; i < 2; ++i)
@@ -752,7 +763,7 @@
       const int Kk = (k == 1) ? 256 : 512;
       const bf16_t* Ao = wsb(c, k == 0 ? OFF_OA : (k == 1 ? OFF_OB : OFF_OC));
       const bf16_t* Wo = wgt(c, k == 0 ? W_OA : (k == 1 ? W_OB : W_OC));
-      gemm_mainloop<1>(Ao + (size_t)mt * 128 * Kk, Kk, Wo + (size_t)nt * 64 * Kk, Kk, Kk, acc, c.lds);
+      gemm_mainloop<1>(Ao + (size_t)mt * 128 * (Kk + PADK), Kk + PADK, Wo + (size_t)nt * 64 * (Kk + PADK), Kk + PADK, Kk, acc, c.lds);
 #pragma unroll
       for (int i = 0; i < 2; ++i)
 #pragma unroll
@@ -766,7 +777,7 @@
       const int row = r0 + 16 * it;
       const f32x4 v = *(const f32x4*)(cl + row * CLD + c4);
       u32x2 p; p.x = pk2(v[0], v[1]); p.y = pk2(v[2], v[3]);
-      *(u32x2*)(mrg + (size_t)(mt * 128 + row) * DM + nt * 64 + c4) = p;
+      *(u32x2*)(mrg + (size_t)(mt * 128 + row) * LDX + nt * 64 + c4) = p;
     }
     __syncthreads();
   }
@@ -776,7 +787,7 @@
   const bf16_t* xb = wsb(c, OFF_XB);
   const float* ss = ss_site(c, c.layer, 3);
   float* ssn = ss_site(c, c.layer + 1, 0);
-  const bf16_t* peb = wsb(c, OFF_PEB) + (size_t)c.layer * TC * 256;
+  const bf16_t* peb = wsb(c, OFF_PEB) + (size_t)c.layer * TC * LDPE;
   float* cl = (float*)c.lds; float* rr = (float*)(c.lds + OFF_RR);
   const int tid = tid_(), lane = tid & 63, w = tid >> 6, wm = w >> 1, h = lane >> 5;
   const int xcd_ = blockIdx.x & 7, slot_ = blockIdx.x >> 3, nslot_ = gridDim.x >> 3;
@@ -784,7 +795,7 @@
     const int mt = xcd_ * 16 + (j_ & 15), nt = j_ >> 4;
     if (tid < 128) rr[tid] = rsqrtf(ss[mt * 128 + tid] * (1.0f / DM) + EPS);
     f32x16 g[2][1]; zero_acc<1>(g);
-    gemm_mainloop<1>(xb + (size_t)mt * 128 * DM, DM, wgt(c, W_PG) + (size_t)nt * 64 * DM, DM, DM, g, c.lds);
+    gemm_mainloop<1>(xb + (size_t)mt * 128 * LDX, LDX, wgt(c, W_PG) + (size_t)nt * 64 * LDX, LDX, DM, g, c.lds);
 #pragma unroll
     for (int i = 0; i < 2; ++i)
 #pragma unroll
@@ -793,7 +804,7 @@
         g[i][0][r] = sigmoidf_(g[i][0][r] * rv);
       }
     f32x16 acc[2][1]; zero_acc<1>(acc);
-    gemm_mainloop<1>(peb + (size_t)mt * 128 * 256, 256, wgt(c, W_PLE) + (size_t)nt * 64 * 256, 256, 256, acc, c.lds);
+    gemm_mainloop<1>(peb + (size_t)mt * 128 * LDPE, LDPE, wgt(c, W_PLE) + (size_t)nt * 64 * LDPE, LDPE, 256, acc, c.lds);
 #pragma unroll
     for (int i = 0; i < 2; ++i)
 #pragma unroll
@@ -862,7 +873,7 @@
       const f32x4 v = *(const f32x4*)(c.xin + gi);
       *(f32x4*)(c.x + gi) = v;
       u32x2 p; p.x = pk2(v[0], v[1]); p.y = pk2(v[2], v[3]);
-      *(u32x2*)(xb + gi) = p;
+      *(u32x2*)(xb + (size_t)row * LDX + i * 256 + lane * 4) = p;
       s += v[0] * v[0] + v[1] * v[1] + v[2] * v[2] + v[3] * v[3];
     }
 #pragma unroll
@@ -877,7 +888,7 @@
     const int L = idx / (TC * 64), r = idx - L * (TC * 64);
     const f32x4 v = *(const f32x4*)(c.pe0 + (size_t)L * c.pe_ls + (size_t)r * 4);
     u32x2 p; p.x = pk2(v[0], v[1]); p.y = pk2(v[2], v[3]);
-    *(u32x2*)(peb + (size_t)idx * 4) = p;
+    *(u32x2*)(peb + ((size_t)L * TC + (r >> 6)) * LDPE + (r & 63) * 4) = p;
   }
 }
 
```
